# Kernel tuning notes

Measured on AMD Instinct MI355X. Metric: run time of the kernel, lower is better.

## Reference

```python
"""Hybrid autoregressive decoder trunk: 4 residual layers, all mixers causal.

Even layers: pre-RMSNorm -> one combined input projection whose columns are split
between token mixer A (chunked causal gMLP spatial gating, 8 channel groups) and
token mixer B (LongNet-style mixture of dilated sliding-window attentions, 8 heads,
QK-norm, NoPE) -> concat -> one output projection -> residual.
Odd layers: pre-RMSNorm -> token mixer C (chunked gated linear attention, GLA) ->
residual.
Every layer: pre-RMSNorm -> gated MLP with causal depthwise conv (width 3) on the
gate branch -> residual.

Input  x: (BATCH, SEQ, D_MODEL) float32 plus per-layer parameters.
Output   : (BATCH, SEQ, D_MODEL).
"""
import jax, jax.numpy as jnp
from jax import lax

D_MODEL = 1024
BATCH = 4
SEQ = 4096
DEPTH = 4

A_GROUPS = 8
A_GROUP_DIM = 64
A_WIDTH = A_GROUPS * A_GROUP_DIM
A_CHUNK = 128
B_HEADS = 8
B_HEAD_DIM = 64
B_WIDTH = B_HEADS * B_HEAD_DIM
B_BRANCHES = ((128, 1), (512, 4), (2048, 16))
B_BLOCK = 128
C_HEADS = 4
C_DK = 128
C_DV = 256
C_GATE_RANK = 16
C_TAU = 16.0
C_CHUNK = 64
D_FF = 2816
CONV_W = 3

EPS = 1e-6
NEG = -1e30
N_EVEN = (DEPTH + 1) // 2
N_ODD = DEPTH // 2
EVEN_IN = 2 * A_WIDTH + 3 * B_WIDTH
ODD_IN = 2 * C_HEADS * C_DK + 2 * C_HEADS * C_DV + C_GATE_RANK


def rms_norm(x, g):
    xf = x.astype(jnp.float32)
    return xf * lax.rsqrt(jnp.mean(xf * xf, -1, keepdims=True) + EPS) * g.astype(jnp.float32)


def layer_norm(x, g, b):
    xf = x.astype(jnp.float32)
    mu = jnp.mean(xf, -1, keepdims=True)
    xc = xf - mu
    return xc * lax.rsqrt(jnp.mean(xc * xc, -1, keepdims=True) + EPS) * g + b


def causal_dwconv(h, w, b):
    S = h.shape[1]
    hp = jnp.pad(h, ((0, 0), (CONV_W - 1, 0), (0, 0)))
    out = b
    for k in range(CONV_W):
        out = out + hp[:, k:k + S] * w[k]
    return out


def chunked_gmlp(u, v, ln_g, ln_b, w_s, b_s):
    Bn, S, _ = u.shape
    nc = S // A_CHUNK
    vn = layer_norm(v, ln_g, ln_b).reshape(Bn, nc, A_CHUNK, A_GROUPS, A_GROUP_DIM)
    causal = jnp.tril(jnp.ones((A_CHUNK, A_CHUNK), dtype=bool))
    ws = jnp.where(causal[None], w_s.astype(jnp.float32), 0.0)
    mixed = jnp.einsum('gts,bnsgc->bntgc', ws, vn) + b_s.astype(jnp.float32).T[:, :, None]
    return u.astype(jnp.float32) * mixed.reshape(Bn, S, A_WIDTH)


def dilated_branch(q, k, v, window, dilation):
    """q, k, v: (B, H, S, hd) float32. Query t attends to t, t-d, ..., t-window.
    Keys are gathered by stride: positions m*d + r form residue subsequences, on
    which the pattern is a causal band of width window//d, evaluated in 128-blocks
    (current + previous block). Returns normalised output and log-denominator."""
    Bn, H, S, hd = q.shape
    span = dilation * B_BLOCK
    Sp = -(-S // span) * span
    M = Sp // dilation
    nb = M // B_BLOCK
    n_back = window // dilation

    def to_blocks(t):
        t = jnp.pad(t, ((0, 0), (0, 0), (0, Sp - S), (0, 0)))
        t = t.reshape(Bn, H, M, dilation, hd)
        t = jnp.moveaxis(t, 3, 2)
        return t.reshape(Bn, H, dilation, nb, B_BLOCK, hd)

    def band(t):
        tp = jnp.pad(t, ((0, 0), (0, 0), (0, 0), (1, 0), (0, 0), (0, 0)))
        return jnp.concatenate([tp[:, :, :, :-1], tp[:, :, :, 1:]], axis=4)

    qb = to_blocks(q)
    kk = band(to_blocks(k))
    vv = band(to_blocks(v))

    i = jnp.arange(B_BLOCK)[:, None]
    j = jnp.arange(2 * B_BLOCK)[None, :]
    dist = B_BLOCK + i - j
    in_band = (dist >= 0) & (dist <= n_back)
    valid = in_band[None] & ((jnp.arange(nb) > 0)[:, None, None] | (j >= B_BLOCK)[None])

    s = jnp.einsum('bhrnic,bhrnjc->bhrnij', qb, kk) * (hd ** -0.5)
    s = jnp.where(valid, s, NEG)
    m = jnp.max(s, -1, keepdims=True)
    p = jnp.exp(s - m)
    den = jnp.sum(p, -1)
    o = jnp.einsum('bhrnij,bhrnjc->bhrnic', p, vv) / den[..., None]
    lse = m[..., 0] + jnp.log(den)

    def from_blocks(t):
        tail = t.shape[5:]
        t = t.reshape((Bn, H, dilation, M) + tail)
        t = jnp.moveaxis(t, 2, 3).reshape((Bn, H, Sp) + tail)
        return t[:, :, :S]

    return from_blocks(o), from_blocks(lse)


def even_mixer(h, w_in, a_ln_g, a_ln_b, a_ws, a_bs, q_g, k_g, w_out):
    Bn, S, _ = h.shape
    z = h @ w_in
    u, v, q, k, vb = jnp.split(
        z, [A_WIDTH, 2 * A_WIDTH, 2 * A_WIDTH + B_WIDTH, 2 * A_WIDTH + 2 * B_WIDTH], axis=-1)
    a_out = chunked_gmlp(jax.nn.gelu(u, approximate=False), jax.nn.gelu(v, approximate=False),
                         a_ln_g, a_ln_b, a_ws, a_bs)

    def heads(t):
        return t.reshape(Bn, S, B_HEADS, B_HEAD_DIM).transpose(0, 2, 1, 3)

    qh = rms_norm(heads(q), q_g)
    kh = rms_norm(heads(k), k_g)
    vh = heads(vb).astype(jnp.float32)
    outs, lses = [], []
    for window, dilation in B_BRANCHES:
        o_r, l_r = dilated_branch(qh, kh, vh, window, dilation)
        outs.append(o_r)
        lses.append(l_r)
    wts = jax.nn.softmax(jnp.stack(lses), axis=0)
    o = jnp.einsum('rbhs,rbhsc->bhsc', wts, jnp.stack(outs))
    b_out = o.transpose(0, 2, 1, 3).reshape(Bn, S, B_WIDTH)
    return jnp.concatenate([a_out, b_out], axis=-1).astype(h.dtype) @ w_out


def gla_chunked(q, k, v, log_a):
    Bn, H, S, dk = q.shape
    dv = v.shape[-1]
    nc = S // C_CHUNK

    def rs(t):
        return t.reshape(Bn, H, nc, C_CHUNK, t.shape[-1])

    q, k, v, log_a = rs(q), rs(k), rs(v), rs(log_a)
    b = jnp.cumsum(log_a, axis=3)
    b_last = b[:, :, :, -1:]
    q_t = q * jnp.exp(b)
    k_t = k * jnp.exp(-b)
    k_s = k * jnp.exp(b_last - b)
    causal = jnp.tril(jnp.ones((C_CHUNK, C_CHUNK), dtype=bool))
    attn = jnp.where(causal, jnp.einsum('bhnik,bhnjk->bhnij', q_t, k_t), 0.0)
    o_intra = jnp.einsum('bhnij,bhnjv->bhniv', attn, v)
    kv = jnp.einsum('bhnjk,bhnjv->bhnkv', k_s, v)
    decay = jnp.exp(b_last[:, :, :, 0])

    def step(state, inp):
        kv_n, d_n = inp
        return d_n[..., None] * state + kv_n, state

    init = jnp.zeros((Bn, H, dk, dv), jnp.float32)
    _, states = lax.scan(step, init, (jnp.moveaxis(kv, 2, 0), jnp.moveaxis(decay, 2, 0)))
    states = jnp.moveaxis(states, 0, 2)
    o_inter = jnp.einsum('bhnik,bhnkv->bhniv', q_t, states)
    return (o_intra + o_inter).reshape(Bn, H, S, dv)


def gla_mixer(h, w_in, w_a2, b_a, head_g, w_out):
    Bn, S, _ = h.shape
    hk, hv = C_HEADS * C_DK, C_HEADS * C_DV
    z = h @ w_in
    q, k, v, r, ga = jnp.split(z, [hk, 2 * hk, 2 * hk + hv, 2 * hk + 2 * hv], axis=-1)

    def heads(t, dh):
        return t.reshape(Bn, S, C_HEADS, dh).transpose(0, 2, 1, 3).astype(jnp.float32)

    log_a = jax.nn.log_sigmoid((ga @ w_a2 + b_a).astype(jnp.float32)) / C_TAU
    o = gla_chunked(heads(q, C_DK) * (C_DK ** -0.5), heads(k, C_DK), heads(v, C_DV),
                    heads(log_a, C_DK))
    o = rms_norm(o, head_g)
    o = o.transpose(0, 2, 1, 3).reshape(Bn, S, hv) * jax.nn.silu(r.astype(jnp.float32))
    return o.astype(h.dtype) @ w_out


def conv_ffn(h, w_gate, w_up, conv_w, conv_b, w_down):
    g = causal_dwconv(h @ w_gate, conv_w, conv_b)
    return (jax.nn.silu(g) * (h @ w_up)) @ w_down


def setup_inputs(seed: int = 0) -> dict:
    key = jax.random.key(seed)
    ks = iter(jax.random.split(key, 32))

    def nrm(shape, scale):
        return jax.random.normal(next(ks), shape, jnp.float32) * scale

    res = (2 * DEPTH) ** -0.5
    return {
        "x": nrm((BATCH, SEQ, D_MODEL), 1.0),
        "norm_mix_g": 1.0 + nrm((DEPTH, D_MODEL), 0.1),
        "norm_ffn_g": 1.0 + nrm((DEPTH, D_MODEL), 0.1),
        "ev_w_in": nrm((N_EVEN, D_MODEL, EVEN_IN), D_MODEL ** -0.5),
        "ev_a_ln_g": 1.0 + nrm((N_EVEN, A_WIDTH), 0.1),
        "ev_a_ln_b": nrm((N_EVEN, A_WIDTH), 0.02),
        "ev_a_ws": nrm((N_EVEN, A_GROUPS, A_CHUNK, A_CHUNK), A_CHUNK ** -0.5),
        "ev_a_bs": 1.0 + nrm((N_EVEN, A_GROUPS, A_CHUNK), 0.1),
        "ev_q_g": 1.0 + nrm((N_EVEN, B_HEAD_DIM), 0.1),
        "ev_k_g": 1.0 + nrm((N_EVEN, B_HEAD_DIM), 0.1),
        "ev_w_out": nrm((N_EVEN, A_WIDTH + B_WIDTH, D_MODEL), (A_WIDTH + B_WIDTH) ** -0.5 * res),
        "od_w_in": nrm((N_ODD, D_MODEL, ODD_IN), D_MODEL ** -0.5),
        "od_w_a2": nrm((N_ODD, C_GATE_RANK, C_HEADS * C_DK), C_GATE_RANK ** -0.5),
        "od_b_a": nrm((N_ODD, C_HEADS * C_DK), 0.5),
        "od_head_g": 1.0 + nrm((N_ODD, C_DV), 0.1),
        "od_w_out": nrm((N_ODD, C_HEADS * C_DV, D_MODEL), (C_HEADS * C_DV) ** -0.5 * res),
        "ffn_w_gate": nrm((DEPTH, D_MODEL, D_FF), D_MODEL ** -0.5),
        "ffn_w_up": nrm((DEPTH, D_MODEL, D_FF), D_MODEL ** -0.5),
        "ffn_conv_w": nrm((DEPTH, CONV_W, D_FF), CONV_W ** -0.5),
        "ffn_conv_b": nrm((DEPTH, D_FF), 0.02),
        "ffn_w_down": nrm((DEPTH, D_FF, D_MODEL), D_FF ** -0.5 * res),
    }


def reference(x, norm_mix_g, norm_ffn_g,
              ev_w_in, ev_a_ln_g, ev_a_ln_b, ev_a_ws, ev_a_bs, ev_q_g, ev_k_g, ev_w_out,
              od_w_in, od_w_a2, od_b_a, od_head_g, od_w_out,
              ffn_w_gate, ffn_w_up, ffn_conv_w, ffn_conv_b, ffn_w_down):
    for layer in range(DEPTH):
        h = rms_norm(x, norm_mix_g[layer]).astype(x.dtype)
        if layer % 2 == 0:
            e = layer // 2
            mix = even_mixer(h, ev_w_in[e], ev_a_ln_g[e], ev_a_ln_b[e], ev_a_ws[e], ev_a_bs[e],
                             ev_q_g[e], ev_k_g[e], ev_w_out[e])
        else:
            o = layer // 2
            mix = gla_mixer(h, od_w_in[o], od_w_a2[o], od_b_a[o], od_head_g[o], od_w_out[o])
        x = x + mix.astype(x.dtype)
        h = rms_norm(x, norm_ffn_g[layer]).astype(x.dtype)
        x = x + conv_ffn(h, ffn_w_gate[layer], ffn_w_up[layer], ffn_conv_w[layer],
                         ffn_conv_b[layer], ffn_w_down[layer]).astype(x.dtype)
    return x
```

## Files before the change

### kernel.hip

```cpp
#include <hip/hip_runtime.h>
#include <cstdio>
#include <cstdint>

#define LAS __attribute__((address_space(3)))
#define GAS __attribute__((address_space(1)))
typedef unsigned short bf16_t;
typedef short bf16x8 __attribute__((ext_vector_type(8)));
typedef float f32x4 __attribute__((ext_vector_type(4)));
typedef float f32x2 __attribute__((ext_vector_type(2)));
typedef unsigned u32x4 __attribute__((ext_vector_type(4)));
typedef unsigned u32x2 __attribute__((ext_vector_type(2)));

constexpr int D = 1024, BATCH = 4, SEQ = 4096, M = BATCH * SEQ, DEPTH = 4;
constexpr int EV_N = 2560, OD_N = 3072, OD_NSRC = 3088, FF = 2816, GU_N = 2 * FF;
constexpr float EPS = 1e-6f;

constexpr size_t MiB = 1u << 20;
constexpr size_t WS_CTL = 0, CTL_ZERO_BYTES = 1 * MiB;
constexpr size_t WS_RSQ = 1 * MiB;
constexpr size_t WS_LNP = 2 * MiB;
constexpr size_t WS_GA = 3 * MiB;
constexpr size_t WS_HALO = 4 * MiB;
constexpr size_t WS_FIXP = 6 * MiB;
constexpr size_t WS_FIXU = 8 * MiB;
constexpr size_t WS_SMALLW = 10 * MiB;
constexpr size_t WS_WMIX = 12 * MiB;
constexpr size_t OFF_EVIN = 0, OFF_EVOUT = 10 * MiB, OFF_ODIN = 14 * MiB, OFF_ODOUT = 26 * MiB;
constexpr size_t WS_WFFN = 42 * MiB;
constexpr size_t OFF_WDOWN = 11 * MiB;
constexpr size_t WS_XB = 60 * MiB;
constexpr size_t WS_Z = 92 * MiB;
constexpr size_t WS_AUX = 188 * MiB;
constexpr size_t WS_END = 252 * MiB;
constexpr int CW_BAR = 4096;

constexpr int NWAVES = 8;
__device__ __forceinline__ unsigned f2bf(float f) { unsigned u = __builtin_bit_cast(unsigned, f); return (u + 0x7fffu + ((u >> 16) & 1u)) >> 16; }
__device__ __forceinline__ unsigned pk2(float lo, float hi) { return f2bf(lo) | (f2bf(hi) << 16); }
__device__ __forceinline__ float bf2f(unsigned short h) { return __builtin_bit_cast(float, (unsigned)h << 16); }
typedef __bf16 bf2_t __attribute__((ext_vector_type(2)));
__device__ __forceinline__ unsigned cvt_pk_bf16(float lo, float hi) { const bf2_t r = __builtin_convertvector((f32x2){lo, hi}, bf2_t); return __builtin_bit_cast(unsigned, r); }
__device__ __forceinline__ float silu_f(float x) { return x * __builtin_amdgcn_rcpf(1.0f + __expf(-x)); }
__device__ __forceinline__ f32x2 gelu_pk(f32x2 v) {
    const f32x2 av = __builtin_elementwise_abs(v), d = av * 0.2316418882f + 1.0f;
    f32x2 t; t.x = __builtin_amdgcn_rcpf(d.x); t.y = __builtin_amdgcn_rcpf(d.y);
    f32x2 q = t * 0.5307027145f + (-0.7265760135f); q = q * t + 0.7107068705f; q = q * t + (-0.142248368f); q = q * t + 0.127414796f; q = q * t;
    const f32x2 s = (v * v) * (-0.72134752044f);
    f32x2 e; e.x = __builtin_amdgcn_exp2f(s.x); e.y = __builtin_amdgcn_exp2f(s.y);
    const f32x2 m = v * (q * e), r = v - m;
    f32x2 o; o.x = v.x < 0.f ? m.x : r.x; o.y = v.y < 0.f ? m.y : r.y; return o;
}
__device__ __forceinline__ f32x4 gelu4(f32x4 v) { f32x2 a = gelu_pk((f32x2){v[0], v[1]}), b = gelu_pk((f32x2){v[2], v[3]}); return (f32x4){a.x, a.y, b.x, b.y}; }
__device__ __forceinline__ float sum4(f32x4 v) { return (v[0] + v[1]) + (v[2] + v[3]); }
__device__ __forceinline__ float dot4(f32x4 v) { return (v[0] * v[0] + v[1] * v[1]) + (v[2] * v[2] + v[3] * v[3]); }
__device__ __forceinline__ u32x4 pack8(f32x4 a, f32x4 b) { u32x4 w; w.x = cvt_pk_bf16(a[0], a[1]); w.y = cvt_pk_bf16(a[2], a[3]); w.z = cvt_pk_bf16(b[0], b[1]); w.w = cvt_pk_bf16(b[2], b[3]); return w; }

namespace pg8 {
constexpr int BM = 256, BK = 64, HALF = 128, HTB = HALF * BK * 2, STAGE_BYTES = 8 * HTB, NXCD = 8, WGM = 8;
__host__ __device__ __forceinline__ int lds_byte(int r, int c) { const int st = (r >> 4) * 2 + (c >> 5), rr = r & 15, cc = c & 31, ob = rr * 64 + cc * 2; return st * 1024 + (ob ^ (((ob >> 9) & 1) << 5)); }
__host__ __device__ __forceinline__ void stage_rc(int b, int& R, int& C) { const int st = b / 1024, sb = b % 1024, swz = sb ^ (((sb >> 9) & 1) << 5); R = (st >> 1) * 16 + swz / 64; C = (st & 1) * 32 + (swz % 64) / 2; }
__host__ __device__ __forceinline__ int perm32(int rho) { const int n = rho >> 4, i = rho & 15; return 8 * (i >> 2) + 4 * n + (i & 3); }
struct Unit { int pm, pn; };
struct Gemm { const bf16_t* A; const bf16_t* Bt; int M, N, K, lda; };
struct StaticOrder {
    int nM, nN, nwg, G, c;
    __device__ void init(int M_, int N_, int G_, int c_) { nM = M_ / BM; nN = N_ / BM; nwg = nM * nN; G = G_; c = c_; }
    __device__ bool next(int i, Unit& u) const {
        const long L = (long)i * G + c; if (L >= nwg) return false;
        int wgid = (int)L; { const int q = nwg / NXCD, r = nwg % NXCD, xcd = wgid % NXCD, off = wgid / NXCD; wgid = (xcd < r ? xcd * (q + 1) : r * (q + 1) + (xcd - r) * q) + off; }
        const int nig = WGM * nN, gid = wgid / nig, fm = gid * WGM, gsz = (nM - fm) < WGM ? (nM - fm) : WGM;
        u.pm = fm + ((wgid % nig) % gsz); u.pn = (wgid % nig) / gsz; return true;
    }
};
template <class Epi>
__device__ __forceinline__ void gemm_phase(LAS unsigned char* lds, const Gemm g, const StaticOrder& S, const Epi& E, const int tid) {
    const int wid = __builtin_amdgcn_readfirstlane(tid >> 6), lane = tid & 63, wr = wid >> 2, wc = wid & 3, fr = lane & 15, fq = lane >> 4;
    const int K = g.K, nt = K / BK, lda = g.lda;
    unsigned voffA[2], voffB[2];
#pragma unroll
    for (int i = 0; i < 2; ++i) { int R, C; stage_rc(tid * 16 + i * 8192, R, C); const int Rb = (R & ~31) + perm32(R & 31);
        voffA[i] = (unsigned)(R * lda + C) * 2u; voffB[i] = (unsigned)(Rb * K + C) * 2u; }
    const size_t kstep = (size_t)(BK * 2);
    const size_t hstepA = (size_t)HALF * lda * 2, hstepB = (size_t)HALF * K * 2;
    const size_t tstepA = 2 * hstepA, tstepB = 2 * hstepB;
    const unsigned ldsw = (unsigned)wid * 1024u;
    const int aoff = lds_byte(wr * 64 + fr, fq * 8), boff = lds_byte(wc * 32 + fr, fq * 8);
#define PG8_SA(b, h) (((b) * 2 + (h)) * HTB)
#define PG8_SB(b, h) ((4 + (b) * 2 + (h)) * HTB)
#define PG8_STAGE(bufoff, gbase, voff) do { _Pragma("unroll") for (int _i = 0; _i < 2; ++_i) \
        __builtin_amdgcn_global_load_lds((const unsigned*)((const char*)(gbase) + (voff)[_i]), (LAS unsigned*)(lds + (bufoff) + ldsw + _i * 8192), 16, 0, 0); } while (0)
#define PG8_LDA(dst, b, h) do { _Pragma("unroll") for (int m = 0; m < 4; ++m) _Pragma("unroll") for (int k = 0; k < 2; ++k) dst[m][k] = *(const LAS bf16x8*)(lds + PG8_SA(b, h) + aoff + m * 2048 + k * 1024); } while (0)
#define PG8_LDB(dst, b, h) do { _Pragma("unroll") for (int n = 0; n < 2; ++n) _Pragma("unroll") for (int k = 0; k < 2; ++k) dst[n][k] = *(const LAS bf16x8*)(lds + PG8_SB(b, h) + boff + n * 2048 + k * 1024); } while (0)
#define PG8_MMA(ai, bj, At, Bt) do { __builtin_amdgcn_s_setprio(1); _Pragma("unroll") for (int m = 0; m < 4; ++m) _Pragma("unroll") for (int n = 0; n < 2; ++n) _Pragma("unroll") for (int k = 0; k < 2; ++k) \
        acc[ai][bj][m][n] = __builtin_amdgcn_mfma_f32_16x16x32_bf16(Bt[n][k], At[m][k], acc[ai][bj][m][n], 0, 0, 0); __builtin_amdgcn_s_setprio(0); } while (0)
#define PG8_WAIT_V(n) asm volatile("s_waitcnt vmcnt(" #n ")" ::: "memory")
#define PG8_WAIT_L(n) asm volatile("s_waitcnt lgkmcnt(" #n ")" ::: "memory")
#define PG8_BAR __builtin_amdgcn_s_barrier()
#define PG8_SCHED __builtin_amdgcn_sched_barrier(0)
    Unit cur, nxt; int ui = 0;
    if (!S.next(0, cur)) return;
    f32x4 acc[2][2][4][2];
#pragma unroll
    for (int a = 0; a < 2; ++a)
#pragma unroll
        for (int b = 0; b < 2; ++b)
#pragma unroll
            for (int m = 0; m < 4; ++m)
#pragma unroll
                for (int n = 0; n < 2; ++n) acc[a][b][m][n] = (f32x4){0.f, 0.f, 0.f, 0.f};
    bf16x8 At[4][2], B0[2][2], B1[2][2];
    const char* cA = (const char*)g.A + (size_t)cur.pm * tstepA; const char* cB = (const char*)g.Bt + (size_t)cur.pn * tstepB;
    PG8_STAGE(PG8_SB(0, 0), cB, voffB); PG8_STAGE(PG8_SB(0, 1), cB + hstepB, voffB); PG8_STAGE(PG8_SA(0, 0), cA, voffA); PG8_STAGE(PG8_SA(0, 1), cA + hstepA, voffA);
    if (wr == 1) PG8_BAR;
    PG8_WAIT_V(2); PG8_BAR;
    PG8_STAGE(PG8_SB(1, 0), cB + kstep, voffB); PG8_STAGE(PG8_SA(1, 0), cA + kstep, voffA); PG8_STAGE(PG8_SB(1, 1), cB + hstepB + kstep, voffB);
    PG8_WAIT_V(6); PG8_BAR;
    for (;;) {
        const bool has_next = S.next(ui + 1, nxt);
        const char* nA = has_next ? (const char*)g.A + (size_t)nxt.pm * tstepA : cA; const char* nB = has_next ? (const char*)g.Bt + (size_t)nxt.pn * tstepB : cB;
        for (int t = 0; t < nt; t += 2) {
            const bool last = (t == nt - 2);
            const char* a1 = cA + (size_t)(t + 1) * kstep;
            const char* a2 = last ? nA : cA + (size_t)(t + 2) * kstep; const char* b2 = last ? nB : cB + (size_t)(t + 2) * kstep;
            const char* a3 = a2 + kstep; const char* b3 = b2 + kstep;
            PG8_LDB(B0, 0, 0); PG8_LDB(B1, 0, 1); PG8_SCHED; PG8_LDA(At, 0, 0); PG8_STAGE(PG8_SA(1, 1), a1 + hstepA, voffA);
            PG8_WAIT_V(8); PG8_WAIT_L(0); PG8_BAR; PG8_MMA(0, 0, At, B0); PG8_MMA(0, 1, At, B1); PG8_BAR; PG8_SCHED;
            PG8_LDA(At, 0, 1); PG8_STAGE(PG8_SB(0, 0), b2, voffB); PG8_STAGE(PG8_SB(0, 1), b2 + hstepB, voffB); PG8_STAGE(PG8_SA(0, 0), a2, voffA);
            PG8_WAIT_V(8); PG8_WAIT_L(0); PG8_BAR; PG8_MMA(1, 0, At, B0); PG8_MMA(1, 1, At, B1); PG8_BAR; PG8_SCHED;
            PG8_LDB(B0, 1, 0); PG8_LDB(B1, 1, 1); PG8_SCHED; PG8_LDA(At, 1, 0); PG8_STAGE(PG8_SA(0, 1), a2 + hstepA, voffA);
            PG8_WAIT_V(8); PG8_WAIT_L(0); PG8_BAR; PG8_MMA(0, 0, At, B0); PG8_MMA(0, 1, At, B1); PG8_BAR; PG8_SCHED;
            PG8_LDA(At, 1, 1); PG8_STAGE(PG8_SB(1, 0), b3, voffB); PG8_STAGE(PG8_SB(1, 1), b3 + hstepB, voffB); PG8_STAGE(PG8_SA(1, 0), a3, voffA);
            PG8_WAIT_V(8); PG8_WAIT_L(0); PG8_BAR; PG8_MMA(1, 0, At, B0); PG8_MMA(1, 1, At, B1); PG8_BAR; PG8_SCHED;
        }
        if (wr == 0) PG8_BAR;
        E(acc, cur, wr, wc, fr, fq);
        if (!has_next) break;
#pragma unroll
        for (int a = 0; a < 2; ++a)
#pragma unroll
            for (int b = 0; b < 2; ++b)
#pragma unroll
                for (int m = 0; m < 4; ++m)
#pragma unroll
                    for (int n = 0; n < 2; ++n) acc[a][b][m][n] = (f32x4){0.f, 0.f, 0.f, 0.f};
        cur = nxt; cA = nA; cB = nB; ++ui;
        if (wr == 1) PG8_BAR;
    }
    PG8_WAIT_V(0);
    PG8_BAR;
#undef PG8_SA
#undef PG8_SB
#undef PG8_STAGE
#undef PG8_LDA
#undef PG8_LDB
#undef PG8_MMA
#undef PG8_WAIT_V
#undef PG8_WAIT_L
#undef PG8_BAR
#undef PG8_SCHED
}
}
using pg8::Unit;

__device__ __forceinline__ void row_rstd(const float* rsq, int rowb, int fq, float (&rs)[2][4]) {
#pragma unroll
    for (int ai = 0; ai < 2; ++ai)
#pragma unroll
        for (int m = 0; m < 4; ++m) {
            const int row = rowb + ai * 128 + m * 16;
            const f32x4 p = *(const f32x4*)(rsq + (size_t)row * 16 + 4 * fq);
            float s = sum4(p); s += __shfl_xor(s, 16); s += __shfl_xor(s, 32);
            rs[ai][m] = rsqrtf(s * (1.0f / 1024.0f) + EPS);
        }
}

struct EpiEvenIn {
    bf16_t* Z; const float* rsq; float* lnp; const float* qg; const float* kg;
    __device__ __forceinline__ void operator()(const f32x4 (&acc)[2][2][4][2], const Unit& u, int wr, int wc, int fr, int fq) const {
        asm volatile("" : "+v"(fr), "+v"(fq));
        const int rowb = u.pm * 256 + wr * 64 + fr, kind = u.pn >> 1;
        float rs[2][4]; row_rstd(rsq, rowb, fq, rs);
        if (kind == 1 || kind == 3) {
            const float* g = (kind == 1) ? qg : kg; const float sc = (kind == 1) ? 0.125f : 1.0f;
            f32x4 gv[2][2];
#pragma unroll
            for (int bj = 0; bj < 2; ++bj)
#pragma unroll
                for (int n = 0; n < 2; ++n) gv[bj][n] = *(const f32x4*)(g + 32 * bj + 8 * fq + 4 * n) * sc;
#pragma unroll
            for (int ai = 0; ai < 2; ++ai)
#pragma unroll
                for (int m = 0; m < 4; ++m) {
                    float ss = 0.f;
#pragma unroll
                    for (int bj = 0; bj < 2; ++bj)
#pragma unroll
                        for (int n = 0; n < 2; ++n) ss += dot4(acc[ai][bj][m][n]);
                    ss += __shfl_xor(ss, 16); ss += __shfl_xor(ss, 32);
                    const float r = rs[ai][m], rh = rsqrtf(ss * r * r * (1.0f / 64.0f) + EPS) * r;
                    bf16_t* rowp = Z + (size_t)(rowb + ai * 128 + m * 16) * EV_N + u.pn * 256 + 64 * wc + 8 * fq;
#pragma unroll
                    for (int bj = 0; bj < 2; ++bj) *(u32x4*)(rowp + 32 * bj) = pack8(acc[ai][bj][m][0] * rh * gv[bj][0], acc[ai][bj][m][1] * rh * gv[bj][1]);
                }
        } else {
#pragma unroll
            for (int ai = 0; ai < 2; ++ai)
#pragma unroll
                for (int m = 0; m < 4; ++m) {
                    const float r = rs[ai][m]; const int row = rowb + ai * 128 + m * 16;
                    bf16_t* rowp = Z + (size_t)row * EV_N + u.pn * 256 + 32 * wc + 8 * fq;
                    float s1 = 0.f, s2 = 0.f;
#pragma unroll
                    for (int bj = 0; bj < 2; ++bj) {
                        f32x4 v0 = acc[ai][bj][m][0] * r, v1 = acc[ai][bj][m][1] * r;
                        if (kind != 4) { v0 = gelu4(v0); v1 = gelu4(v1); }
                        if (kind == 2) { s1 += sum4(v0) + sum4(v1); s2 += dot4(v0) + dot4(v1); }
                        *(u32x4*)(rowp + 128 * bj) = pack8(v0, v1);
                    }
                    if (kind == 2) {
                        s1 += __shfl_xor(s1, 16); s1 += __shfl_xor(s1, 32); s2 += __shfl_xor(s2, 16); s2 += __shfl_xor(s2, 32);
                        if (fq == 0) *(f32x2*)(lnp + ((size_t)row * 8 + (u.pn & 1) * 4 + wc) * 2) = (f32x2){s1, s2};
                    }
                }
        }
    }
};

struct EpiOddIn {
    bf16_t* Z; const float* rsq;
    __device__ __forceinline__ void operator()(const f32x4 (&acc)[2][2][4][2], const Unit& u, int wr, int wc, int fr, int fq) const {
        asm volatile("" : "+v"(fr), "+v"(fq));
        const int rowb = u.pm * 256 + wr * 64 + fr;
        float rs[2][4]; row_rstd(rsq, rowb, fq, rs);
        const float sc = (u.pn < 2) ? 0.08838834764831845f : 1.0f; const bool act = (u.pn >= 8);
#pragma unroll
        for (int ai = 0; ai < 2; ++ai)
#pragma unroll
            for (int m = 0; m < 4; ++m) {
                const float r = rs[ai][m] * sc;
                bf16_t* rowp = Z + (size_t)(rowb + ai * 128 + m * 16) * OD_N + u.pn * 256 + 32 * wc + 8 * fq;
#pragma unroll
                for (int bj = 0; bj < 2; ++bj) {
                    f32x4 v0 = acc[ai][bj][m][0] * r, v1 = acc[ai][bj][m][1] * r;
                    if (act) {
#pragma unroll
                        for (int e = 0; e < 4; ++e) { v0[e] = silu_f(v0[e]); v1[e] = silu_f(v1[e]); }
                    }
                    *(u32x4*)(rowp + 128 * bj) = pack8(v0, v1);
                }
            }
    }
};

struct EpiRes {
    const float* xin; float* xout; bf16_t* xb; float* rsq;
    __device__ __forceinline__ void operator()(const f32x4 (&acc)[2][2][4][2], const Unit& u, int wr, int wc, int fr, int fq) const {
        asm volatile("" : "+v"(fr), "+v"(fq));
        const int rowb = u.pm * 256 + wr * 64 + fr;
#pragma unroll
        for (int ai = 0; ai < 2; ++ai)
#pragma unroll
            for (int m = 0; m < 4; ++m) {
                const int row = rowb + ai * 128 + m * 16; const size_t off = (size_t)row * D + u.pn * 256 + 32 * wc + 8 * fq;
                float ss = 0.f;
#pragma unroll
                for (int bj = 0; bj < 2; ++bj) {
                    const f32x4 o0 = *(const f32x4*)(xin + off + 128 * bj) + acc[ai][bj][m][0], o1 = *(const f32x4*)(xin + off + 128 * bj + 4) + acc[ai][bj][m][1];
                    *(f32x4*)(xout + off + 128 * bj) = o0; *(f32x4*)(xout + off + 128 * bj + 4) = o1;
                    *(u32x4*)(xb + off + 128 * bj) = pack8(o0, o1);
                    ss += dot4(o0) + dot4(o1);
                }
                ss += __shfl_xor(ss, 16); ss += __shfl_xor(ss, 32);
                if (fq == 0) rsq[(size_t)row * 16 + u.pn * 4 + wc] = ss;
            }
    }
};

#define DPP_MOV(old, src, ctrl, bc) __builtin_bit_cast(float, __builtin_amdgcn_update_dpp(__builtin_bit_cast(int, (float)(old)), __builtin_bit_cast(int, (float)(src)), (ctrl), 0xf, 0xf, (bc)))

struct EpiF1 {
    bf16_t* H; const float* rsq; const float* cw; const float* cb; float* halo; float* fixp; float* fixu; LAS float* ldsx;
    __device__ __forceinline__ void operator()(const f32x4 (&acc)[2][2][4][2], const Unit& u, int wr, int wc, int fr, int fq) const {
        asm volatile("" : "+v"(fr), "+v"(fq));
        const int rowb = u.pm * 256 + wr * 64 + fr, ch0 = u.pn * 128 + 32 * wc + 8 * fq, lc = 32 * wc + 8 * fq;
        float rs[2][4]; row_rstd(rsq, rowb, fq, rs);
        f32x4 w0[2], w1[2], w2[2], bb[2];
#pragma unroll
        for (int n = 0; n < 2; ++n) { w0[n] = *(const f32x4*)(cw + ch0 + 4 * n); w1[n] = *(const f32x4*)(cw + FF + ch0 + 4 * n); w2[n] = *(const f32x4*)(cw + 2 * FF + ch0 + 4 * n); bb[n] = *(const f32x4*)(cb + ch0 + 4 * n); }
        if (fr >= 14) {
#pragma unroll
            for (int ai = 0; ai < 2; ++ai)
#pragma unroll
                for (int n = 0; n < 2; ++n) {
                    const f32x4 gvl = acc[ai][0][3][n] * rs[ai][3];
                    *(LAS f32x4*)(ldsx + ((ai * 2 + wr) * 2 + (fr - 14)) * 128 + lc + 4 * n) = gvl;
                    if (ai == 1 && wr == 1) *(f32x4*)(halo + ((size_t)u.pm * 2 + (fr - 14)) * FF + ch0 + 4 * n) = gvl;
                }
        }
        asm volatile("s_waitcnt lgkmcnt(0)" ::: "memory"); __builtin_amdgcn_s_barrier(); asm volatile("" ::: "memory");
        const bool fix = (u.pm & 15) != 0;
#pragma unroll
        for (int ai = 0; ai < 2; ++ai) {
            const int blk = ai * 2 + wr;
            f32x4 pv[2];
#pragma unroll
            for (int n = 0; n < 2; ++n) {
                pv[n] = (f32x4){0.f, 0.f, 0.f, 0.f};
                if (blk > 0 && fr >= 14) pv[n] = *(const LAS f32x4*)(ldsx + ((blk - 1) * 2 + (fr - 14)) * 128 + lc + 4 * n);
            }
#pragma unroll
            for (int m = 0; m < 4; ++m) {
                const float r = rs[ai][m]; const int row = rowb + ai * 128 + m * 16;
                f32x4 hv[2], pre[2], upv[2], cur[2];
#pragma unroll
                for (int n = 0; n < 2; ++n) {
                    cur[n] = acc[ai][0][m][n] * r; upv[n] = acc[ai][1][m][n] * r;
#pragma unroll
                    for (int e = 0; e < 4; ++e) {
                        const float c = cur[n][e], p = pv[n][e];
                        const float t1 = DPP_MOV(0.f, p, 0x10F, true);
                        const float g1 = DPP_MOV(t1, c, 0x111, false);
                        const float t2 = DPP_MOV(0.f, p, 0x10E, true);
                        const float g2 = DPP_MOV(t2, c, 0x112, false);
                        const float pr = bb[n][e] + w2[n][e] * c + w1[n][e] * g1 + w0[n][e] * g2;
                        pre[n][e] = pr; hv[n][e] = silu_f(pr) * upv[n][e];
                    }
                }
                *(u32x4*)(H + (size_t)row * FF + ch0) = pack8(hv[0], hv[1]);
                if (fix && blk == 0 && m == 0 && fr < 2) {
#pragma unroll
                    for (int n = 0; n < 2; ++n) { *(f32x4*)(fixp + ((size_t)u.pm * 2 + fr) * FF + ch0 + 4 * n) = pre[n]; *(f32x4*)(fixu + ((size_t)u.pm * 2 + fr) * FF + ch0 + 4 * n) = upv[n]; }
                }
                pv[0] = cur[0]; pv[1] = cur[1];
            }
        }
    }
};

#define XB_TMO      128
#define XB_XCNT(j)  (256  + 64 * (j))
#define XB_XSUB(j)  (1280 + 64 * (j))
#define XB_XGEN(j)  (2304 + 64 * (j))
#define XB_TOP      3328
#define XB_TOPGEN   3392
#define XCD_BAR_WORDS 3456
#define XB_SPIN_CAP (1u << 18)
__device__ __forceinline__ unsigned xb_ld(unsigned* p)              { return __hip_atomic_load(p, __ATOMIC_RELAXED, __HIP_MEMORY_SCOPE_AGENT); }
__device__ __forceinline__ unsigned xb_add(unsigned* p, unsigned v) { return __hip_atomic_fetch_add(p, v, __ATOMIC_RELAXED, __HIP_MEMORY_SCOPE_AGENT); }
__device__ __forceinline__ unsigned xb_xcc_id() { return (unsigned)__builtin_amdgcn_s_getreg((3 << 11) | 20) & 0xFu; }
#define XB_SPIN(cond, bar) do { unsigned _sp = 0; while (cond) { __builtin_amdgcn_s_sleep(1); \
    if ((++_sp & 255u) == 0u) { if (xb_ld(&(bar)[XB_TMO])) break; if (_sp > XB_SPIN_CAP) { atomicAdd(&(bar)[XB_TMO], 1u); break; } } } } while (0)
struct XcdBarrier { unsigned* bar; unsigned x; volatile LAS unsigned* st; };
__device__ __forceinline__ XcdBarrier xcd_barrier_post(unsigned* bar, volatile LAS unsigned* st) {
    XcdBarrier b; b.bar = bar; b.x = xb_xcc_id(); b.st = st;
    if (threadIdx.x == 0) (void)xb_add(&bar[XB_XCNT(b.x)], 1u);
    return b;
}
__device__ __forceinline__ void xcd_barrier_complete(unsigned* bar, unsigned x, unsigned& nloc, unsigned& nx) {
    const unsigned G = gridDim.x * gridDim.y * gridDim.z;
    unsigned sum, cnt, mine, sp = 0u;
    for (;;) {
        sum = 0u; cnt = 0u; mine = 0u;
#pragma unroll
        for (unsigned j = 0; j < 16; ++j) { const unsigned c = xb_ld(&bar[XB_XCNT(j)]); sum += c; cnt += (c > 0u) ? 1u : 0u; mine = (j == x) ? c : mine; }
        if (sum == G) break;
        __builtin_amdgcn_s_sleep(1);
        if ((++sp & 255u) == 0u) { if (xb_ld(&bar[XB_TMO])) break; if (sp > XB_SPIN_CAP) { atomicAdd(&bar[XB_TMO], 1u); break; } }
    }
    nloc = mine > 0u ? mine : 1u; nx = cnt > 0u ? cnt : 1u;
}
__device__ __forceinline__ void xcd_barrier(const XcdBarrier& b) {
    asm volatile("s_waitcnt vmcnt(0)" ::: "memory");
    __syncthreads();
    if (threadIdx.x == 0) {
        unsigned* bar = b.bar;
        __builtin_amdgcn_s_waitcnt(0);
        unsigned nloc = b.st[0], nx = b.st[1];
        if (nloc == 0u) { xcd_barrier_complete(bar, b.x, nloc, nx); b.st[0] = nloc; b.st[1] = nx; }
        const unsigned old = xb_add(&bar[XB_XSUB(b.x)], 1u);
        const unsigned gen = old / nloc;
        if (old + 1u == (gen + 1u) * nloc) {
            __builtin_amdgcn_fence(__ATOMIC_RELEASE, "agent");
            asm volatile("s_waitcnt vmcnt(0)" ::: "memory");
            const unsigned og = xb_add(&bar[XB_TOP], 1u);
            const unsigned tg = og / nx;
            if (og + 1u == (tg + 1u) * nx) xb_add(&bar[XB_TOPGEN], 1u);
            else XB_SPIN(xb_ld(&bar[XB_TOPGEN]) == tg, bar);
            __builtin_amdgcn_fence(__ATOMIC_ACQUIRE, "agent");
            xb_add(&bar[XB_XGEN(b.x)], 1u);
            asm volatile("s_waitcnt vmcnt(0)" ::: "memory");
        } else {
            XB_SPIN(xb_ld(&bar[XB_XGEN(b.x)]) == gen, bar);
            __builtin_amdgcn_fence(__ATOMIC_ACQUIRE, "agent");
            asm volatile("s_waitcnt vmcnt(0)" ::: "memory");
        }
    }
    __syncthreads();
}

__device__ __forceinline__ void transpose_item(const float* W, int ldw, int col0, const float* gk, bf16_t* WT, int K, int dstrow0, int k0, LAS float* scr, int lane) {
#pragma unroll 8
    for (int i = 0; i < 32; ++i) { const int kk = 2 * i + (lane >> 5); float v = W[(size_t)(k0 + kk) * ldw + col0 + (lane & 31)]; if (gk) v *= gk[k0 + kk]; scr[kk * 33 + (lane & 31)] = v; }
    asm volatile("s_waitcnt lgkmcnt(0)" ::: "memory");
    const int c = lane & 7;
#pragma unroll
    for (int j = 0; j < 4; ++j) { const int n = (lane >> 3) + 8 * j; const LAS float* s = scr + (8 * c) * 33 + n;
        u32x4 o; o.x = pk2(s[0 * 33], s[1 * 33]); o.y = pk2(s[2 * 33], s[3 * 33]); o.z = pk2(s[4 * 33], s[5 * 33]); o.w = pk2(s[6 * 33], s[7 * 33]);
        *(u32x4*)(WT + (size_t)(dstrow0 + n) * K + k0 + 8 * c) = o; }
    asm volatile("s_waitcnt lgkmcnt(0)" ::: "memory");
}
__device__ __forceinline__ void conv_item(const float* W, const float* W2, int ldw, int K, int Ndst, const float* gk, bf16_t* WT, int map, int item, LAS float* scr, int lane) {
    const int nblk = Ndst / 32, kb = item / nblk, nb = item % nblk, dstrow0 = 32 * nb;
    const float* src = W; int col0 = dstrow0;
    if (map == 1) {
        const int pn = nb >> 3, j = nb & 7, bj = j >> 2, wc = j & 3, kind = pn >> 1, zc = 256 * pn + 64 * wc + 32 * bj;
        if (kind == 1) col0 = 1024 + (zc - 512);
        else if (kind == 2) col0 = 512 + (dstrow0 - 1024);
        else if (kind == 3) col0 = 1536 + (zc - 1536);
    } else if (map == 2) {
        const int pn = nb >> 3, j = nb & 7, bj = j >> 2;
        col0 = 128 * pn + 32 * (j & 3); src = bj ? W2 : W;
    }
    transpose_item(src, ldw, col0, gk, WT, K, dstrow0, 64 * kb, scr, lane);
}


__device__ __forceinline__ void ph_gmlp_simple(LAS unsigned char* lds, bf16_t* Z, const float* LNP, const float* ln_g, const float* ln_b, const float* wsp, const float* bsp, int tid, int G) {
    LAS float* vn = (LAS float*)lds;
    for (int item = blockIdx.x; item < (M / 128) * 8; item += G) {
        const int chunk = item >> 3, g = item & 7, m0 = chunk * 128;
        for (int idx = tid; idx < 128 * 64; idx += NWAVES * 64) {
            const int s = idx >> 6, c = idx & 63; const size_t row = m0 + s;
            float s1 = 0.f, s2 = 0.f;
            for (int k = 0; k < 8; ++k) { s1 += LNP[(row * 8 + k) * 2]; s2 += LNP[(row * 8 + k) * 2 + 1]; }
            const float mean = s1 * (1.f / 512.f), var = s2 * (1.f / 512.f) - mean * mean, rstd = rsqrtf(var + EPS);
            const float gv = bf2f(Z[row * EV_N + 1024 + 64 * g + c]);
            vn[idx] = (gv - mean) * rstd * ln_g[64 * g + c] + ln_b[64 * g + c];
        }
        __syncthreads();
        for (int idx = tid; idx < 128 * 64; idx += NWAVES * 64) {
            const int t = idx >> 6, c = idx & 63; const size_t row = m0 + t;
            float a = bsp[g * 128 + t];
            const float* wr = wsp + ((size_t)g * 128 + t) * 128;
            for (int s2 = 0; s2 <= t; ++s2) a += wr[s2] * vn[s2 * 64 + c];
            const float gu = bf2f(Z[row * EV_N + 64 * g + c]);
            Z[row * EV_N + 64 * g + c] = (bf16_t)f2bf(gu * a);
        }
        __syncthreads();
    }
}
__device__ __forceinline__ void ph_attn_simple(bf16_t* Z, int gw, int NGW, int lane) {
    for (int wv = gw; wv < M * 8; wv += NGW) {
        const int m = wv >> 3, h = wv & 7, t = m & (SEQ - 1), mb = m - t;
        const float q = bf2f(Z[(size_t)m * EV_N + 512 + 64 * h + lane]);
        float ms[3], ls[3], os[3];
#pragma unroll
        for (int r = 0; r < 3; ++r) {
            const int dil = (r == 0) ? 1 : (r == 1) ? 4 : 16;
            float mx = -1e30f, l = 0.f, o = 0.f;
            for (int j = 0; j <= 128; ++j) {
                const int tk = t - j * dil; if (tk < 0) break;
                const size_t kr = (size_t)(mb + tk) * EV_N;
                float sc = q * bf2f(Z[kr + 1536 + 64 * h + lane]);
#pragma unroll
                for (int o2 = 1; o2 < 64; o2 <<= 1) sc += __shfl_xor(sc, o2);
                const float mn = fmaxf(mx, sc), al = __expf(mx - mn), p = __expf(sc - mn);
                l = l * al + p; o = o * al + p * bf2f(Z[kr + 2048 + 64 * h + lane]); mx = mn;
            }
            ms[r] = mx; ls[r] = l; os[r] = o / l;
        }
        const float l0 = ms[0] + __logf(ls[0]), l1 = ms[1] + __logf(ls[1]), l2 = ms[2] + __logf(ls[2]);
        const float mm = fmaxf(l0, fmaxf(l1, l2)), e0 = __expf(l0 - mm), e1 = __expf(l1 - mm), e2 = __expf(l2 - mm), inv = 1.f / (e0 + e1 + e2);
        Z[(size_t)m * EV_N + 512 + 64 * h + lane] = (bf16_t)f2bf((e0 * os[0] + e1 * os[1] + e2 * os[2]) * inv);
    }
}
__device__ __forceinline__ void ph_ga_simple(const float* X, const float* RSQ, const float* gmix, const float* w_in, float* GA, int gw, int NGW, int lane) {
    for (int m = gw; m < M; m += NGW) {
        float acc[16];
#pragma unroll
        for (int j = 0; j < 16; ++j) acc[j] = 0.f;
        for (int i = 0; i < 16; ++i) {
            const int k = i * 64 + lane; const float xv = X[(size_t)m * D + k] * gmix[k];
            const f32x4* wr = (const f32x4*)(w_in + (size_t)k * OD_NSRC + 3072);
#pragma unroll
            for (int j4 = 0; j4 < 4; ++j4) { const f32x4 w = wr[j4]; acc[4 * j4] += xv * w[0]; acc[4 * j4 + 1] += xv * w[1]; acc[4 * j4 + 2] += xv * w[2]; acc[4 * j4 + 3] += xv * w[3]; }
        }
        float s = 0.f;
        for (int j = 0; j < 16; ++j) s += RSQ[(size_t)m * 16 + j];
        const float rstd = rsqrtf(s * (1.f / 1024.f) + EPS);
#pragma unroll
        for (int j = 0; j < 16; ++j) {
            float v = acc[j];
#pragma unroll
            for (int o = 1; o < 64; o <<= 1) v += __shfl_xor(v, o);
            if (lane == j) GA[(size_t)m * 16 + j] = v * rstd;
        }
    }
}
__device__ __forceinline__ void ph_gla_simple(LAS unsigned char* lds, const bf16_t* Z, const float* GA, const float* w_a2, const float* b_a, float* ORAW, int tid, int G) {
    LAS float* sa = (LAS float*)lds; LAS float* sk = sa + 256; LAS float* sq = sk + 256;
    for (int item = blockIdx.x; item < 16; item += G) {
        const int b = item >> 2, h = item & 3, v = tid;
        float S[128];
#pragma unroll
        for (int k = 0; k < 128; ++k) S[k] = 0.f;
        float wa[16]; float ba = 0.f;
#pragma unroll
        for (int j = 0; j < 16; ++j) wa[j] = 0.f;
        if (v < 128) {
#pragma unroll
            for (int j = 0; j < 16; ++j) wa[j] = w_a2[j * 512 + h * 128 + v];
            ba = b_a[h * 128 + v]; }
        for (int t = 0; t < SEQ; ++t) {
            const size_t m = (size_t)b * SEQ + t; const int buf = (t & 1) * 128;
            if (v < 128) {
                float xg = ba;
#pragma unroll
                for (int j = 0; j < 16; ++j) xg += GA[m * 16 + j] * wa[j];
                const float ls = fminf(xg, 0.f) - log1pf(__expf(-fabsf(xg)));
                sa[buf + v] = __expf(ls * (1.f / 16.f));
                sk[buf + v] = bf2f(Z[m * OD_N + 512 + 128 * h + v]);
                sq[buf + v] = bf2f(Z[m * OD_N + 128 * h + v]);
            }
            __syncthreads();
            if (v < 256) {
                const float vv = bf2f(Z[m * OD_N + 1024 + 256 * h + v]);
                float o = 0.f;
#pragma unroll
                for (int k = 0; k < 128; ++k) { S[k] = sa[buf + k] * S[k] + sk[buf + k] * vv; o += sq[buf + k] * S[k]; }
                ORAW[m * 1024 + 256 * h + v] = o;
            }
        }
        __syncthreads();
    }
}
__device__ __forceinline__ void ph_gla_post_simple(bf16_t* Z, const float* ORAW, const float* head_g, int gw, int NGW, int lane) {
    for (int wv = gw; wv < M * 4; wv += NGW) {
        const int m = wv >> 2, h = wv & 3;
        const f32x4 o = *(const f32x4*)(ORAW + (size_t)m * 1024 + 256 * h + 4 * lane);
        float ss = dot4(o);
#pragma unroll
        for (int k = 1; k < 64; k <<= 1) ss += __shfl_xor(ss, k);
        const float rstd = rsqrtf(ss * (1.f / 256.f) + EPS);
        const f32x4 hg = *(const f32x4*)(head_g + 4 * lane);
        bf16_t* sr = Z + (size_t)m * OD_N + 2048 + 256 * h + 4 * lane;
        bf16_t* dst = Z + (size_t)m * OD_N + 1024 + 256 * h + 4 * lane;
        u32x2 w; w.x = pk2(o[0] * rstd * hg[0] * bf2f(sr[0]), o[1] * rstd * hg[1] * bf2f(sr[1])); w.y = pk2(o[2] * rstd * hg[2] * bf2f(sr[2]), o[3] * rstd * hg[3] * bf2f(sr[3]));
        *(u32x2*)dst = w;
    }
}


typedef short s16x4 __attribute__((ext_vector_type(4)));
__device__ __forceinline__ bf16x8 tr_pair(const LAS unsigned char* p0, const LAS unsigned char* p1) {
    const s16x4 lo = __builtin_amdgcn_ds_read_tr16_b64_v4i16((LAS s16x4*)p0), hi = __builtin_amdgcn_ds_read_tr16_b64_v4i16((LAS s16x4*)p1);
    return __builtin_shufflevector(lo, hi, 0, 1, 2, 3, 4, 5, 6, 7);
}
constexpr int AT_KSTR = 144, AT_VSTR = 160, AT_VOFF = 256 * AT_KSTR;
__device__ __forceinline__ void attn_item(LAS unsigned char* lds, bf16_t* Z, const int dlog, const int idx, const bool final, bf16_t* Pout, float* Lout,
                                          const bf16_t* P1, const bf16_t* P2, const float* L1, const float* L2, const int tid) {
    const int lane = tid & 63, w = __builtin_amdgcn_readfirstlane(tid >> 6), fr = lane & 15, g = lane >> 4;
    const int nbl = 5 - dlog, bh = idx >> 5, b = bh >> 3, h = bh & 7, rn = idx & 31, r = rn >> nbl, n = rn & ((1 << nbl) - 1);
    const size_t mb = (size_t)b * SEQ;
#pragma unroll
    for (int pass = 0; pass < 4; ++pass) {
        const int row = pass * 64 + (tid >> 3), ch = tid & 7, tok = (((128 * (n - 1) + row)) << dlog) + r;
        u32x4 kv = (u32x4){0u, 0u, 0u, 0u}, vv = (u32x4){0u, 0u, 0u, 0u};
        if (tok >= 0) { const bf16_t* src = Z + (mb + tok) * EV_N + 64 * h + 8 * ch; kv = *(const u32x4*)(src + 1536); vv = *(const u32x4*)(src + 2048); }
        *(LAS u32x4*)(lds + row * AT_KSTR + 16 * ch) = kv;
        *(LAS u32x4*)(lds + AT_VOFF + row * AT_VSTR + 16 * ch) = vv;
    }
    const int tq = ((128 * n + 16 * w + fr) << dlog) + r;
    const bf16_t* qp = Z + (mb + tq) * EV_N + 512 + 64 * h;
    const bf16x8 q0 = *(const bf16x8*)(qp + 8 * g), q1 = *(const bf16x8*)(qp + 32 + 8 * g);
    __syncthreads();
    f32x4 st[9];
#pragma unroll
    for (int kt = 0; kt < 9; ++kt) {
        const LAS unsigned char* kr = lds + (16 * w + 16 * kt + fr) * AT_KSTR + 16 * g;
        const bf16x8 a0 = *(const LAS bf16x8*)kr, a1 = *(const LAS bf16x8*)(kr + 64);
        f32x4 c = (f32x4){0.f, 0.f, 0.f, 0.f};
        c = __builtin_amdgcn_mfma_f32_16x16x32_bf16(a0, q0, c, 0, 0, 0);
        c = __builtin_amdgcn_mfma_f32_16x16x32_bf16(a1, q1, c, 0, 0, 0);
        st[kt] = c;
    }
    float mx = -1e30f;
#pragma unroll
    for (int kt = 0; kt < 9; ++kt) {
        const bool tv = (n > 0) || (kt >= 8 - w);
#pragma unroll
        for (int e = 0; e < 4; ++e) {
            const int jj = 4 * g + e;
            bool ok = tv; if (kt == 0) ok = ok && (jj >= fr); if (kt == 8) ok = ok && (jj <= fr);
            const float sv = ok ? st[kt][e] : -1e30f; st[kt][e] = sv; mx = fmaxf(mx, sv);
        }
    }
    mx = fmaxf(mx, __shfl_xor(mx, 16)); mx = fmaxf(mx, __shfl_xor(mx, 32));
    float l = 0.f;
#pragma unroll
    for (int kt = 0; kt < 9; ++kt)
#pragma unroll
        for (int e = 0; e < 4; ++e) { const float p = __expf(st[kt][e] - mx); st[kt][e] = p; l += p; }
    l += __shfl_xor(l, 16); l += __shfl_xor(l, 32);
    f32x4 ot[4];
#pragma unroll
    for (int dt = 0; dt < 4; ++dt) ot[dt] = (f32x4){0.f, 0.f, 0.f, 0.f};
    const int qq = fr >> 2, pp = fr & 3;
#pragma unroll
    for (int ks2 = 0; ks2 < 5; ++ks2) {
        const int T0 = 2 * ks2, T1 = (ks2 < 4) ? 2 * ks2 + 1 : 2 * ks2;
        u32x4 pb; pb.x = cvt_pk_bf16(st[T0][0], st[T0][1]); pb.y = cvt_pk_bf16(st[T0][2], st[T0][3]);
        if (ks2 < 4) { pb.z = cvt_pk_bf16(st[T1][0], st[T1][1]); pb.w = cvt_pk_bf16(st[T1][2], st[T1][3]); } else { pb.z = 0u; pb.w = 0u; }
        const bf16x8 bfrag = __builtin_bit_cast(bf16x8, pb);
        const LAS unsigned char* v0 = lds + AT_VOFF + (16 * w + 16 * T0 + 4 * g + qq) * AT_VSTR + 8 * pp;
        const LAS unsigned char* v1 = lds + AT_VOFF + (16 * w + 16 * T1 + 4 * g + qq) * AT_VSTR + 8 * pp;
#pragma unroll
        for (int dt = 0; dt < 4; ++dt) ot[dt] = __builtin_amdgcn_mfma_f32_16x16x32_bf16(tr_pair(v0 + 32 * dt, v1 + 32 * dt), bfrag, ot[dt], 0, 0, 0);
    }
    const float inv = 1.0f / l, lse = mx + __logf(l);
    if (!final) {
        bf16_t* op = Pout + (mb + tq) * 512 + 64 * h + 4 * g;
#pragma unroll
        for (int dt = 0; dt < 4; ++dt) { u32x2 o; o.x = cvt_pk_bf16(ot[dt][0] * inv, ot[dt][1] * inv); o.y = cvt_pk_bf16(ot[dt][2] * inv, ot[dt][3] * inv); *(u32x2*)(op + 16 * dt) = o; }
        if (g == 0) Lout[(mb + tq) * 8 + h] = lse;
    } else {
        const float l1 = L1[(mb + tq) * 8 + h], l2 = L2[(mb + tq) * 8 + h];
        const float mm = fmaxf(lse, fmaxf(l1, l2)), e0 = __expf(lse - mm), e1 = __expf(l1 - mm), e2 = __expf(l2 - mm), rs = 1.0f / (e0 + e1 + e2);
        const float w0 = e0 * rs * inv, w1 = e1 * rs, w2 = e2 * rs;
        const bf16_t* p1 = P1 + (mb + tq) * 512 + 64 * h + 4 * g; const bf16_t* p2 = P2 + (mb + tq) * 512 + 64 * h + 4 * g;
        bf16_t* op = Z + (mb + tq) * EV_N + 512 + 64 * h + 4 * g;
#pragma unroll
        for (int dt = 0; dt < 4; ++dt) {
            const u32x2 a = *(const u32x2*)(p1 + 16 * dt), c = *(const u32x2*)(p2 + 16 * dt);
            const float r0 = w0 * ot[dt][0] + w1 * bf2f((unsigned short)(a.x & 0xffffu)) + w2 * bf2f((unsigned short)(c.x & 0xffffu));
            const float r1 = w0 * ot[dt][1] + w1 * bf2f((unsigned short)(a.x >> 16)) + w2 * bf2f((unsigned short)(c.x >> 16));
            const float r2 = w0 * ot[dt][2] + w1 * bf2f((unsigned short)(a.y & 0xffffu)) + w2 * bf2f((unsigned short)(c.y & 0xffffu));
            const float r3 = w0 * ot[dt][3] + w1 * bf2f((unsigned short)(a.y >> 16)) + w2 * bf2f((unsigned short)(c.y >> 16));
            u32x2 o; o.x = cvt_pk_bf16(r0, r1); o.y = cvt_pk_bf16(r2, r3); *(u32x2*)(op + 16 * dt) = o;
        }
    }
    __syncthreads();
}
constexpr int GM_STR = 160;
__device__ __forceinline__ void gmlp_item(LAS unsigned char* lds, bf16_t* Z, const float* LNP, const float* ln_g, const float* ln_b, const bf16_t* Wbf, const float* bs, const int item, const int tid) {
    const int lane = tid & 63, w = __builtin_amdgcn_readfirstlane(tid >> 6), fr = lane & 15, g4 = lane >> 4;
    const int chunk = item >> 3, g = item & 7, m0 = chunk * 128;
    {
        const int s = tid >> 2, c0 = (tid & 3) * 16; const size_t row = m0 + s;
        float s1 = 0.f, s2 = 0.f;
#pragma unroll
        for (int k = 0; k < 4; ++k) { const f32x4 p = *(const f32x4*)(LNP + row * 16 + 4 * k); s1 += p[0] + p[2]; s2 += p[1] + p[3]; }
        const float mean = s1 * (1.f / 512.f), var = s2 * (1.f / 512.f) - mean * mean, rstd = rsqrtf(var + EPS);
        const bf16_t* gp = Z + row * EV_N + 1024 + 64 * g + c0;
#pragma unroll
        for (int hh = 0; hh < 2; ++hh) {
            const u32x4 raw = *(const u32x4*)(gp + 8 * hh);
            const f32x4 la = *(const f32x4*)(ln_g + 64 * g + c0 + 8 * hh), lb = *(const f32x4*)(ln_g + 64 * g + c0 + 8 * hh + 4);
            const f32x4 ba = *(const f32x4*)(ln_b + 64 * g + c0 + 8 * hh), bb = *(const f32x4*)(ln_b + 64 * g + c0 + 8 * hh + 4);
            f32x4 x0, x1;
            x0[0] = bf2f((unsigned short)(raw.x & 0xffffu)); x0[1] = bf2f((unsigned short)(raw.x >> 16)); x0[2] = bf2f((unsigned short)(raw.y & 0xffffu)); x0[3] = bf2f((unsigned short)(raw.y >> 16));
            x1[0] = bf2f((unsigned short)(raw.z & 0xffffu)); x1[1] = bf2f((unsigned short)(raw.z >> 16)); x1[2] = bf2f((unsigned short)(raw.w & 0xffffu)); x1[3] = bf2f((unsigned short)(raw.w >> 16));
            x0 = (x0 - mean) * rstd * la + ba; x1 = (x1 - mean) * rstd * lb + bb;
            *(LAS u32x4*)(lds + s * GM_STR + (c0 + 8 * hh) * 2) = pack8(x0, x1);
        }
    }
    __syncthreads();
    f32x4 acc[4];
#pragma unroll
    for (int ct = 0; ct < 4; ++ct) acc[ct] = (f32x4){0.f, 0.f, 0.f, 0.f};
    const int t = 16 * w + fr, qq = fr >> 2, pp = fr & 3;
    const bf16_t* wrow = Wbf + ((size_t)g * 128 + t) * 128 + 8 * g4;
#pragma unroll
    for (int ks = 0; ks < 4; ++ks) {
        if (32 * ks <= 16 * w + 15) {
            const bf16x8 bfr = *(const bf16x8*)(wrow + 32 * ks);
            const LAS unsigned char* a0 = lds + (32 * ks + 8 * g4 + qq) * GM_STR + 8 * pp;
#pragma unroll
            for (int ct = 0; ct < 4; ++ct) acc[ct] = __builtin_amdgcn_mfma_f32_16x16x32_bf16(tr_pair(a0 + 32 * ct, a0 + 4 * GM_STR + 32 * ct), bfr, acc[ct], 0, 0, 0);
        }
    }
    const float bias = bs[g * 128 + t];
    bf16_t* up = Z + (size_t)(m0 + t) * EV_N + 64 * g + 4 * g4;
#pragma unroll
    for (int ct = 0; ct < 4; ++ct) {
        const u32x2 a = *(const u32x2*)(up + 16 * ct);
        u32x2 o; o.x = cvt_pk_bf16(bf2f((unsigned short)(a.x & 0xffffu)) * (acc[ct][0] + bias), bf2f((unsigned short)(a.x >> 16)) * (acc[ct][1] + bias));
        o.y = cvt_pk_bf16(bf2f((unsigned short)(a.y & 0xffffu)) * (acc[ct][2] + bias), bf2f((unsigned short)(a.y >> 16)) * (acc[ct][3] + bias));
        *(u32x2*)(up + 16 * ct) = o;
    }
    __syncthreads();
}


constexpr int GL_GAL = 0, GL_SEG = 4096, GL_A = 8192;
constexpr int G1_KSSTR = 144, G1_V = GL_A + 128 * G1_KSSTR, GL_VSTR = 544;
constexpr int G3_QSTR = 272, G3_KT = GL_A + 64 * G3_QSTR, G3_V = G3_KT + 64 * G3_QSTR, G3_SSQ = G3_V + 64 * GL_VSTR;
__device__ __forceinline__ void gla_decay(LAS unsigned char* lds, const float* GA, const float* w_a2, const float* b_a, const int h, const size_t m0, const int tid, float (&bl)[2][8], float (&tot)[2]) {
    LAS float* gal = (LAS float*)(lds + GL_GAL); LAS float* seg = (LAS float*)(lds + GL_SEG);
    const int kp = tid & 63, s8 = tid >> 6;
    if (tid < 256) *(LAS f32x4*)(gal + 4 * tid) = *(const f32x4*)(GA + m0 * 16 + 4 * tid);
    float wa[2][16], ba[2];
#pragma unroll
    for (int c = 0; c < 2; ++c) {
#pragma unroll
        for (int j = 0; j < 16; ++j) wa[c][j] = w_a2[j * 512 + 128 * h + 2 * kp + c];
        ba[c] = b_a[128 * h + 2 * kp + c]; }
    __syncthreads();
    float run[2] = {0.f, 0.f};
#pragma unroll
    for (int i = 0; i < 8; ++i) {
        const LAS f32x4* gr = (const LAS f32x4*)(gal + (8 * s8 + i) * 16);
        const f32x4 g0 = gr[0], g1 = gr[1], g2 = gr[2], g3 = gr[3];
#pragma unroll
        for (int c = 0; c < 2; ++c) {
            float x = ba[c];
#pragma unroll
            for (int j = 0; j < 4; ++j) x += g0[j] * wa[c][j] + g1[j] * wa[c][4 + j] + g2[j] * wa[c][8 + j] + g3[j] * wa[c][12 + j];
            const float ls = fminf(x, 0.f) - __logf(1.0f + __expf(-fabsf(x)));
            run[c] += ls * (1.0f / 16.0f); bl[c][i] = run[c];
        }
    }
    *(LAS f32x2*)(seg + s8 * 128 + 2 * kp) = (f32x2){run[0], run[1]};
    __syncthreads();
    float pre[2] = {0.f, 0.f}; tot[0] = 0.f; tot[1] = 0.f;
#pragma unroll
    for (int q = 0; q < 8; ++q) { const f32x2 sv = *(const LAS f32x2*)(seg + q * 128 + 2 * kp); if (q < s8) { pre[0] += sv.x; pre[1] += sv.y; } tot[0] += sv.x; tot[1] += sv.y; }
#pragma unroll
    for (int i = 0; i < 8; ++i) { bl[0][i] += pre[0]; bl[1][i] += pre[1]; }
}
__device__ __forceinline__ void gla_stage_v(LAS unsigned char* vl, const bf16_t* Z, const int h, const size_t m0, const int tid) {
#pragma unroll
    for (int p = 0; p < 4; ++p) { const int idx = p * 512 + tid, t = idx >> 5, ch = idx & 31;
        *(LAS u32x4*)(vl + t * GL_VSTR + 16 * ch) = *(const u32x4*)(Z + (m0 + t) * OD_N + 1024 + 256 * h + 8 * ch); }
}
__device__ __forceinline__ void gla_g1_item(LAS unsigned char* lds, const bf16_t* Z, const float* GA, const float* w_a2, const float* b_a, bf16_t* KVT, float* DEC, const int item, const int tid) {
    const int lane = tid & 63, w = __builtin_amdgcn_readfirstlane(tid >> 6), fr = lane & 15, g = lane >> 4;
    const int bh = item >> 6, n = item & 63, h = bh & 3; const size_t m0 = (size_t)(bh >> 2) * SEQ + 64 * n;
    float bl[2][8], tot[2];
    gla_decay(lds, GA, w_a2, b_a, h, m0, tid, bl, tot);
    const int kp = tid & 63, s8 = tid >> 6;
    {
        float ks[2][8];
#pragma unroll
        for (int i = 0; i < 8; ++i) {
            const unsigned kk = *(const unsigned*)(Z + (m0 + 8 * s8 + i) * OD_N + 512 + 128 * h + 2 * kp);
            ks[0][i] = bf2f((unsigned short)(kk & 0xffffu)) * __expf(tot[0] - bl[0][i]); ks[1][i] = bf2f((unsigned short)(kk >> 16)) * __expf(tot[1] - bl[1][i]);
        }
#pragma unroll
        for (int c = 0; c < 2; ++c)
            *(LAS u32x4*)(lds + GL_A + (2 * kp + c) * G1_KSSTR + 16 * s8) = pack8((f32x4){ks[c][0], ks[c][1], ks[c][2], ks[c][3]}, (f32x4){ks[c][4], ks[c][5], ks[c][6], ks[c][7]});
        if (s8 == 0) *(f32x2*)(DEC + (size_t)item * 128 + 2 * kp) = (f32x2){__expf(tot[0]), __expf(tot[1])};
    }
    gla_stage_v(lds + G1_V, Z, h, m0, tid);
    __syncthreads();
    const LAS unsigned char* ar = lds + GL_A + (16 * w + fr) * G1_KSSTR + 16 * g;
    const bf16x8 a0 = *(const LAS bf16x8*)ar, a1 = *(const LAS bf16x8*)(ar + 64);
    const int qq = fr >> 2, pp = fr & 3;
    const LAS unsigned char* vb = lds + G1_V + (8 * g + qq) * GL_VSTR + 8 * pp;
    bf16_t* outp = KVT + (size_t)item * 32768 + (size_t)fr * 128 + 16 * w + 4 * g;
#pragma unroll
    for (int vt = 0; vt < 16; ++vt) {
        f32x4 c = (f32x4){0.f, 0.f, 0.f, 0.f};
        c = __builtin_amdgcn_mfma_f32_16x16x32_bf16(a0, tr_pair(vb + 32 * vt, vb + 4 * GL_VSTR + 32 * vt), c, 0, 0, 0);
        c = __builtin_amdgcn_mfma_f32_16x16x32_bf16(a1, tr_pair(vb + 32 * GL_VSTR + 32 * vt, vb + 36 * GL_VSTR + 32 * vt), c, 0, 0, 0);
        u32x2 o; o.x = cvt_pk_bf16(c[0], c[1]); o.y = cvt_pk_bf16(c[2], c[3]);
        *(u32x2*)(outp + (size_t)vt * 16 * 128) = o;
    }
    __syncthreads();
}
__device__ __forceinline__ void gla_scan(bf16_t* KVT, const float* DEC, const int tid, const int G) {
    for (int gid = blockIdx.x * (NWAVES * 64) + tid; gid < 16 * 8192; gid += G * NWAVES * 64) {
        const int bh = gid >> 13, off = (gid & 8191) * 4, k4 = gid & 31;
        bf16_t* p = KVT + (size_t)bh * 64 * 32768 + off; const float* dp = DEC + (size_t)bh * 64 * 128 + 4 * k4;
        f32x4 S = (f32x4){0.f, 0.f, 0.f, 0.f};
        for (int n0 = 0; n0 < 64; n0 += 8) {
            u32x2 kv[8]; f32x4 dc[8];
#pragma unroll
            for (int i = 0; i < 8; ++i) { kv[i] = *(const u32x2*)(p + (size_t)(n0 + i) * 32768); dc[i] = *(const f32x4*)(dp + (n0 + i) * 128); }
#pragma unroll
            for (int i = 0; i < 8; ++i) {
                u32x2 o; o.x = cvt_pk_bf16(S[0], S[1]); o.y = cvt_pk_bf16(S[2], S[3]);
                *(u32x2*)(p + (size_t)(n0 + i) * 32768) = o;
                S[0] = dc[i][0] * S[0] + bf2f((unsigned short)(kv[i].x & 0xffffu)); S[1] = dc[i][1] * S[1] + bf2f((unsigned short)(kv[i].x >> 16));
                S[2] = dc[i][2] * S[2] + bf2f((unsigned short)(kv[i].y & 0xffffu)); S[3] = dc[i][3] * S[3] + bf2f((unsigned short)(kv[i].y >> 16));
            }
        }
    }
}
__device__ __forceinline__ void gla_g3_item(LAS unsigned char* lds, bf16_t* Z, const float* GA, const float* w_a2, const float* b_a, const bf16_t* KVT, const float* head_g, const int item, const int tid) {
    const int lane = tid & 63, w = __builtin_amdgcn_readfirstlane(tid >> 6), fr = lane & 15, g = lane >> 4;
    const int bh = item >> 6, n = item & 63, h = bh & 3; const size_t m0 = (size_t)(bh >> 2) * SEQ + 64 * n;
    float bl[2][8], tot[2];
    gla_decay(lds, GA, w_a2, b_a, h, m0, tid, bl, tot);
    const int kp = tid & 63, s8 = tid >> 6;
#pragma unroll
    for (int i = 0; i < 8; ++i) {
        const int t = 8 * s8 + i;
        const unsigned qv = *(const unsigned*)(Z + (m0 + t) * OD_N + 128 * h + 2 * kp), kv = *(const unsigned*)(Z + (m0 + t) * OD_N + 512 + 128 * h + 2 * kp);
        const float e0 = __expf(bl[0][i]), e1 = __expf(bl[1][i]), f0 = __expf(-bl[0][i]), f1 = __expf(-bl[1][i]);
        *(LAS unsigned*)(lds + GL_A + t * G3_QSTR + 4 * kp) = cvt_pk_bf16(bf2f((unsigned short)(qv & 0xffffu)) * e0, bf2f((unsigned short)(qv >> 16)) * e1);
        *(LAS unsigned*)(lds + G3_KT + t * G3_QSTR + 4 * kp) = cvt_pk_bf16(bf2f((unsigned short)(kv & 0xffffu)) * f0, bf2f((unsigned short)(kv >> 16)) * f1);
    }
    gla_stage_v(lds + G3_V, Z, h, m0, tid);
    __syncthreads();
    u32x4 pb[4][2];
#pragma unroll
    for (int tt = 0; tt < 4; ++tt) {
        bf16x8 qf[4];
#pragma unroll
        for (int ks = 0; ks < 4; ++ks) qf[ks] = *(const LAS bf16x8*)(lds + GL_A + (16 * tt + fr) * G3_QSTR + 64 * ks + 16 * g);
        u32x2 pk[4];
#pragma unroll
        for (int jt = 0; jt < 4; ++jt) {
            if (jt <= tt) {
                f32x4 c = (f32x4){0.f, 0.f, 0.f, 0.f};
#pragma unroll
                for (int ks = 0; ks < 4; ++ks) c = __builtin_amdgcn_mfma_f32_16x16x32_bf16(*(const LAS bf16x8*)(lds + G3_KT + (16 * jt + fr) * G3_QSTR + 64 * ks + 16 * g), qf[ks], c, 0, 0, 0);
                if (jt == tt) {
#pragma unroll
                    for (int e = 0; e < 4; ++e) c[e] = (4 * g + e <= fr) ? c[e] : 0.f;
                }
                pk[jt].x = cvt_pk_bf16(c[0], c[1]); pk[jt].y = cvt_pk_bf16(c[2], c[3]);
            } else { pk[jt].x = 0u; pk[jt].y = 0u; }
        }
        pb[tt][0] = (u32x4){pk[0].x, pk[0].y, pk[1].x, pk[1].y}; pb[tt][1] = (u32x4){pk[2].x, pk[2].y, pk[3].x, pk[3].y};
    }
    const int qq = fr >> 2, pp = fr & 3;
    f32x4 acc[2][4];
    float ssq[4] = {0.f, 0.f, 0.f, 0.f};
#pragma unroll
    for (int vi = 0; vi < 2; ++vi) {
        const int vt = 2 * w + vi;
        bf16x8 sf[4];
        const bf16_t* sp = KVT + (size_t)item * 32768 + (size_t)(16 * vt + fr) * 128 + 8 * g;
#pragma unroll
        for (int ks = 0; ks < 4; ++ks) sf[ks] = *(const bf16x8*)(sp + 32 * ks);
        const LAS unsigned char* vb = lds + G3_V + (4 * g + qq) * GL_VSTR + 32 * vt + 8 * pp;
        const bf16x8 va = tr_pair(vb, vb + 16 * GL_VSTR), vc = tr_pair(vb + 32 * GL_VSTR, vb + 48 * GL_VSTR);
#pragma unroll
        for (int tt = 0; tt < 4; ++tt) {
            f32x4 c = (f32x4){0.f, 0.f, 0.f, 0.f};
#pragma unroll
            for (int ks = 0; ks < 4; ++ks) c = __builtin_amdgcn_mfma_f32_16x16x32_bf16(sf[ks], *(const LAS bf16x8*)(lds + GL_A + (16 * tt + fr) * G3_QSTR + 64 * ks + 16 * g), c, 0, 0, 0);
            c = __builtin_amdgcn_mfma_f32_16x16x32_bf16(va, __builtin_bit_cast(bf16x8, pb[tt][0]), c, 0, 0, 0);
            if (tt >= 2) c = __builtin_amdgcn_mfma_f32_16x16x32_bf16(vc, __builtin_bit_cast(bf16x8, pb[tt][1]), c, 0, 0, 0);
            acc[vi][tt] = c; ssq[tt] += dot4(c);
        }
    }
    LAS float* sl = (LAS float*)(lds + G3_SSQ);
#pragma unroll
    for (int tt = 0; tt < 4; ++tt) { float v = ssq[tt]; v += __shfl_xor(v, 16); v += __shfl_xor(v, 32); if (g == 0) sl[w * 64 + 16 * tt + fr] = v; }
    __syncthreads();
#pragma unroll
    for (int tt = 0; tt < 4; ++tt) {
        float tsum = 0.f;
#pragma unroll
        for (int q = 0; q < 8; ++q) tsum += sl[q * 64 + 16 * tt + fr];
        const float rstd = rsqrtf(tsum * (1.0f / 256.0f) + EPS);
#pragma unroll
        for (int vi = 0; vi < 2; ++vi) {
            const int vc0 = 32 * w + 16 * vi + 4 * g;
            const f32x4 hg = *(const f32x4*)(head_g + vc0);
            bf16_t* row = Z + (m0 + 16 * tt + fr) * OD_N + 256 * h + vc0;
            const u32x2 sr = *(const u32x2*)(row + 2048);
            const f32x4 c = acc[vi][tt];
            u32x2 o; o.x = cvt_pk_bf16(c[0] * rstd * hg[0] * bf2f((unsigned short)(sr.x & 0xffffu)), c[1] * rstd * hg[1] * bf2f((unsigned short)(sr.x >> 16)));
            o.y = cvt_pk_bf16(c[2] * rstd * hg[2] * bf2f((unsigned short)(sr.y & 0xffffu)), c[3] * rstd * hg[3] * bf2f((unsigned short)(sr.y >> 16)));
            *(u32x2*)(row + 1024) = o;
        }
    }
    __syncthreads();
}
__device__ __forceinline__ void ga_group(LAS unsigned char* lds, const bf16_t* XB, const float* RSQ, const bf16_t* WGA, float* GA, const int grp, const int tid) {
    const int lane = tid & 63, w = __builtin_amdgcn_readfirstlane(tid >> 6), fr = lane & 15, g = lane >> 4, tt = w & 3, kh = w >> 2;
    const bf16_t* ap = XB + (size_t)(64 * grp + 16 * tt + fr) * D + 512 * kh + 8 * g; const bf16_t* bp = WGA + (size_t)fr * D + 512 * kh + 8 * g;
    f32x4 c = (f32x4){0.f, 0.f, 0.f, 0.f};
#pragma unroll 4
    for (int ks = 0; ks < 16; ++ks) c = __builtin_amdgcn_mfma_f32_16x16x32_bf16(*(const bf16x8*)(ap + 32 * ks), *(const bf16x8*)(bp + 32 * ks), c, 0, 0, 0);
    LAS float* pl = (LAS float*)lds;
#pragma unroll
    for (int e = 0; e < 4; ++e) pl[(kh * 64 + 16 * tt + 4 * g + e) * 16 + fr] = c[e];
    __syncthreads();
    for (int i = tid; i < 64 * 16; i += NWAVES * 64) {
        const int t = i >> 4; const size_t row = (size_t)64 * grp + t;
        float s = 0.f;
#pragma unroll
        for (int q = 0; q < 4; ++q) s += sum4(*(const f32x4*)(RSQ + row * 16 + 4 * q));
        GA[row * 16 + (i & 15)] = (pl[i] + pl[1024 + i]) * rsqrtf(s * (1.0f / 1024.0f) + EPS);
    }
    __syncthreads();
}

constexpr int RING_BYTES = 131072, LDSCTL_OFF = RING_BYTES, MISC_OFF = LDSCTL_OFF + 320, LDSX_OFF = RING_BYTES + 1024, LDS_BYTES = 147456;
constexpr int NPHASE = 1 + 8 * DEPTH;
struct Args { const float* in[21]; float* out; unsigned char* ws; int ph_lo, ph_hi, li, pad; };

__global__ void __launch_bounds__(NWAVES * 64, 2) mega(Args args) {
    extern __shared__ __attribute__((aligned(16))) unsigned char lds_raw[];
    LAS unsigned char* lds = (LAS unsigned char*)lds_raw;
    volatile LAS unsigned* MISC = (volatile LAS unsigned*)(lds + MISC_OFF);
    const int G = gridDim.x;
    unsigned* ctl = (unsigned*)(args.ws + WS_CTL);
    for (int u = threadIdx.x; u < (LDS_BYTES - LDSCTL_OFF) / 4; u += NWAVES * 64) ((LAS unsigned*)(lds + LDSCTL_OFF))[u] = 0u;
    __syncthreads();
    XcdBarrier bar = xcd_barrier_post(ctl + CW_BAR + args.li * XCD_BAR_WORDS, MISC + 8);

    typedef const float* cfp_t;
    const __attribute__((address_space(4))) cfp_t* inp0 = (const __attribute__((address_space(4))) cfp_t*)__builtin_amdgcn_kernarg_segment_ptr();

    bool first = true;
    for (int ph = args.ph_lo; ph < args.ph_hi; ++ph) {
        if (ph > 0) { const int L_ = (ph - 1) >> 3, sub_ = (ph - 1) & 7; if ((L_ & 1) == 0 && sub_ == 3) continue; }
        if (!first) xcd_barrier(bar);
        first = false;
        const __attribute__((address_space(4))) cfp_t* inp = inp0; asm volatile("" : "+s"(inp));
        unsigned char* ws = args.ws; asm volatile("" : "+s"(ws));
        int tid = threadIdx.x; asm volatile("" : "+v"(tid));
        const int lane = tid & 63, wave = __builtin_amdgcn_readfirstlane(tid >> 6);
        const int gw = blockIdx.x * NWAVES + wave, NGW = G * NWAVES;
        LAS float* scr = (LAS float*)(lds + wave * 16384);
        float* X = args.out; asm volatile("" : "+s"(X));
        bf16_t* XB = (bf16_t*)(ws + WS_XB); bf16_t* Z = (bf16_t*)(ws + WS_Z);
        float* RSQ = (float*)(ws + WS_RSQ); float* LNP = (float*)(ws + WS_LNP);
        float* HALO = (float*)(ws + WS_HALO); float* FIXP = (float*)(ws + WS_FIXP); float* FIXU = (float*)(ws + WS_FIXU);
        bf16_t* WGU = (bf16_t*)(ws + WS_WFFN); bf16_t* WDN = (bf16_t*)(ws + WS_WFFN + OFF_WDOWN);
        if (ph == 0) {
            constexpr int I_EVIN = 16 * (EV_N / 32), I_SQ = 16 * 32, I_ODIN = 16 * (OD_N / 32);
            constexpr int PER = I_EVIN + I_SQ + I_ODIN + I_SQ;
            for (int it = gw; it < 2 * PER; it += NGW) {
                const int e = it / PER; int r = it % PER;
                if (r < I_EVIN) { conv_item(inp[3] + (size_t)e * D * EV_N, nullptr, EV_N, D, EV_N, inp[1] + (size_t)(2 * e) * D, (bf16_t*)(ws + WS_WMIX + OFF_EVIN) + (size_t)e * EV_N * D, 1, r, scr, lane); continue; } r -= I_EVIN;
                if (r < I_SQ) { conv_item(inp[10] + (size_t)e * D * D, nullptr, D, D, D, nullptr, (bf16_t*)(ws + WS_WMIX + OFF_EVOUT) + (size_t)e * D * D, 0, r, scr, lane); continue; } r -= I_SQ;
                if (r < I_ODIN) { conv_item(inp[11] + (size_t)e * D * OD_NSRC, nullptr, OD_NSRC, D, OD_N, inp[1] + (size_t)(2 * e + 1) * D, (bf16_t*)(ws + WS_WMIX + OFF_ODIN) + (size_t)e * OD_N * D, 0, r, scr, lane); continue; } r -= I_ODIN;
                conv_item(inp[15] + (size_t)e * D * D, nullptr, D, D, D, nullptr, (bf16_t*)(ws + WS_WMIX + OFF_ODOUT) + (size_t)e * D * D, 0, r, scr, lane);
            }
            for (int i = blockIdx.x * (NWAVES * 64) + tid; i < 2 * 8 * 128 * 128; i += G * NWAVES * 64) {
                const int tt = (i >> 7) & 127, ss = i & 127;
                ((bf16_t*)(ws + WS_SMALLW))[i] = (bf16_t)((ss <= tt) ? f2bf(inp[6][i]) : 0u);
            }
            for (int i = blockIdx.x * (NWAVES * 64) + tid; i < 2 * 16 * 1024; i += G * NWAVES * 64) {
                const int o = i >> 14, j = (i >> 10) & 15, k = i & 1023;
                ((bf16_t*)(ws + WS_SMALLW + 512 * 1024))[i] = (bf16_t)f2bf(inp[11][((size_t)o * D + k) * OD_NSRC + 3072 + j] * inp[1][(size_t)(2 * o + 1) * D + k]);
            }
            for (int m = gw; m < M; m += NGW) {
                const f32x4* xr = (const f32x4*)(inp[0] + (size_t)m * D) + lane; f32x4 v[4]; float s = 0.f;
#pragma unroll
                for (int j = 0; j < 4; ++j) { v[j] = xr[64 * j]; s += dot4(v[j]); }
#pragma unroll
                for (int o = 1; o < 64; o <<= 1) s += __shfl_xor(s, o);
                u32x2* o8 = (u32x2*)(XB + (size_t)m * D) + lane;
#pragma unroll
                for (int j = 0; j < 4; ++j) { u32x2 w; w.x = pk2(v[j][0], v[j][1]); w.y = pk2(v[j][2], v[j][3]); o8[64 * j] = w; }
                if (lane < 16) RSQ[(size_t)m * 16 + lane] = (lane == 0) ? s : 0.f;
            }
        } else {
            const int L = (ph - 1) >> 3, sub = (ph - 1) & 7, e = L >> 1; const bool even = (L & 1) == 0;
            if (sub == 0) {
                pg8::StaticOrder S;
                if (even) {
                    pg8::Gemm g{XB, (const bf16_t*)(ws + WS_WMIX + OFF_EVIN) + (size_t)e * EV_N * D, M, EV_N, D, D}; S.init(M, EV_N, G, (int)blockIdx.x);
                    EpiEvenIn E{Z, RSQ, LNP, inp[8] + e * 64, inp[9] + e * 64};
                    pg8::gemm_phase<EpiEvenIn>(lds, g, S, E, tid);
                } else {
                    pg8::Gemm g{XB, (const bf16_t*)(ws + WS_WMIX + OFF_ODIN) + (size_t)e * OD_N * D, M, OD_N, D, D}; S.init(M, OD_N, G, (int)blockIdx.x);
                    EpiOddIn E{Z, RSQ};
                    pg8::gemm_phase<EpiOddIn>(lds, g, S, E, tid);
                    for (int grp = blockIdx.x; grp < M / 64; grp += G) ga_group(lds, XB, RSQ, (const bf16_t*)(ws + WS_SMALLW + 512 * 1024) + (size_t)e * 16 * D, (float*)(ws + WS_GA), grp, tid);
                }
            } else if (sub == 1) {
                if (even) {
                    bf16_t* P1 = (bf16_t*)(ws + WS_AUX); bf16_t* P2 = (bf16_t*)(ws + WS_AUX + 16 * MiB); float* L1 = (float*)(ws + WS_AUX + 32 * MiB); float* L2 = L1 + (size_t)M * 8;
                    for (int it = blockIdx.x; it < 3072; it += G) {
                        if (it < 1024) attn_item(lds, Z, 0, it, false, P1, L1, nullptr, nullptr, nullptr, nullptr, tid);
                        else if (it < 2048) attn_item(lds, Z, 2, it - 1024, false, P2, L2, nullptr, nullptr, nullptr, nullptr, tid);
                        else gmlp_item(lds, Z, LNP, inp[4] + e * 512, inp[5] + e * 512, (const bf16_t*)(ws + WS_SMALLW) + (size_t)e * 8 * 128 * 128, inp[7] + e * 8 * 128, it - 2048, tid);
                    }
                } else {
                    for (int it = blockIdx.x; it < 1024; it += G) gla_g1_item(lds, Z, (const float*)(ws + WS_GA), inp[12] + (size_t)e * 16 * 512, inp[13] + e * 512, (bf16_t*)(ws + WS_AUX), LNP, it, tid);
                }
            } else if (sub == 2 && even) {
                const bf16_t* P1 = (const bf16_t*)(ws + WS_AUX); const bf16_t* P2 = (const bf16_t*)(ws + WS_AUX + 16 * MiB); const float* L1 = (const float*)(ws + WS_AUX + 32 * MiB); const float* L2 = L1 + (size_t)M * 8;
                for (int it = blockIdx.x; it < 1024; it += G) attn_item(lds, Z, 4, it, true, nullptr, nullptr, P1, P2, L1, L2, tid);
            } else if (sub == 2) {
                gla_scan((bf16_t*)(ws + WS_AUX), LNP, tid, G);
            } else if (sub == 3) {
                for (int it = blockIdx.x; it < 1024; it += G) gla_g3_item(lds, Z, (const float*)(ws + WS_GA), inp[12] + (size_t)e * 16 * 512, inp[13] + e * 512, (const bf16_t*)(ws + WS_AUX), inp[14] + e * 256, it, tid);
            } else if (sub == 4 || sub == 7) {
                if (sub == 4) {
                    constexpr int I_GU = 16 * (GU_N / 32), I_DN = (FF / 64) * 32;
                    const float* wg = inp[16] + (size_t)L * D * FF; const float* wu = inp[17] + (size_t)L * D * FF; const float* wd = inp[20] + (size_t)L * FF * D;
                    for (int it = gw; it < I_GU + I_DN; it += NGW) {
                        if (it < I_GU) conv_item(wg, wu, FF, D, GU_N, inp[2] + (size_t)L * D, WGU, 2, it, scr, lane);
                        else conv_item(wd, nullptr, D, FF, D, nullptr, WDN, 0, it - I_GU, scr, lane);
                    }
                    __syncthreads();
                }
                pg8::StaticOrder S; S.init(M, D, G, (int)blockIdx.x);
                pg8::Gemm g;
                if (sub == 7) g = pg8::Gemm{Z, WDN, M, D, FF, FF};
                else if (even) g = pg8::Gemm{Z, (const bf16_t*)(ws + WS_WMIX + OFF_EVOUT) + (size_t)e * D * D, M, D, D, EV_N};
                else g = pg8::Gemm{Z + 1024, (const bf16_t*)(ws + WS_WMIX + OFF_ODOUT) + (size_t)e * D * D, M, D, D, OD_N};
                const float* xin = (L == 0 && sub == 4) ? inp[0] : X;
                EpiRes E{xin, X, XB, RSQ};
                pg8::gemm_phase<EpiRes>(lds, g, S, E, tid);
            } else if (sub == 5) {
                pg8::StaticOrder S; S.init(M, GU_N, G, (int)blockIdx.x);
                pg8::Gemm g{XB, WGU, M, GU_N, D, D};
                EpiF1 E{Z, RSQ, inp[18] + (size_t)L * 3 * FF, inp[19] + (size_t)L * FF, HALO, FIXP, FIXU, (LAS float*)(lds + LDSX_OFF)};
                pg8::gemm_phase<EpiF1>(lds, g, S, E, tid);
            } else if (sub == 6) {
                const float* cw = inp[18] + (size_t)L * 3 * FF;
                for (int idx = blockIdx.x * (NWAVES * 64) + tid; idx < 64 * 2 * FF; idx += G * NWAVES * 64) {
                    const int pm = idx / (2 * FF), rem = idx % (2 * FF), j = rem / FF, c = rem % FF;
                    if ((pm & 15) == 0) continue;
                    const float h1 = HALO[((size_t)(pm - 1) * 2 + 1) * FF + c], h0 = HALO[((size_t)(pm - 1) * 2 + 0) * FF + c];
                    float pre = FIXP[((size_t)pm * 2 + j) * FF + c];
                    if (j == 0) pre += cw[FF + c] * h1 + cw[c] * h0; else pre += cw[c] * h1;
                    Z[(size_t)(pm * 256 + j) * FF + c] = (bf16_t)f2bf(silu_f(pre) * FIXU[((size_t)pm * 2 + j) * FF + c]);
                }
            }
        }
    }
}

extern "C" void kernel_launch(void* const* d_in, const int* in_sizes, int n_in, void* d_out, int out_size, void* d_ws, size_t ws_size, hipStream_t stream) {
    static int grid = 0;
    if (grid == 0) {
        if (n_in != 21 || out_size != M * D || ws_size < WS_END) { fprintf(stderr, "kernel_launch: unexpected shapes (n_in %d out %d ws %zu)\n", n_in, out_size, ws_size); grid = -1; return; }
        int dev = 0, cus = 0, per_cu = 0;
        hipGetDevice(&dev); hipDeviceGetAttribute(&cus, hipDeviceAttributeMultiprocessorCount, dev);
        hipFuncSetAttribute((const void*)mega, hipFuncAttributeMaxDynamicSharedMemorySize, LDS_BYTES);
        hipOccupancyMaxActiveBlocksPerMultiprocessor(&per_cu, (const void*)mega, NWAVES * 64, LDS_BYTES);
        (void)hipGetLastError();
        if (per_cu < 1) per_cu = 1;
        if (per_cu > 1) per_cu = 1;
        grid = cus * per_cu;
        fprintf(stderr, "kernel_launch: grid %d (cus %d), ws %zu\n", grid, cus, ws_size);
    }
    if (grid < 0) return;
    hipMemsetAsync((char*)d_ws + WS_CTL, 0, CTL_ZERO_BYTES, stream);
    Args a{};
    for (int i = 0; i < 21; ++i) a.in[i] = (const float*)d_in[i];
    a.out = (float*)d_out; a.ws = (unsigned char*)d_ws;
    a.ph_lo = 0; a.ph_hi = NPHASE; a.li = 0;
    void* kargs[] = {&a};
    hipError_t le = hipLaunchCooperativeKernel((const void*)mega, dim3(grid), dim3(NWAVES * 64), kargs, LDS_BYTES, stream);
    if (le != hipSuccess) fprintf(stderr, "cooperative launch failed: %s\n", hipGetErrorString(le));
}
```

Measured before the change: 2.599 ms.

## Annotate global pointers, block-wide weight transpose, fold conv fixup into down-proj phase

All global pointers are tagged with address space 1 so the compiler can emit global loads and stores instead of flat ones. The per-wave 64x32 weight transpose becomes a block-wide 128x128 tile using vectorized loads and packed bf16 writes to LDS. The separate conv-halo fixup phase (sub 6) is removed and its work is done at the start of the down-projection phase for the row tiles each block will process. This removes one grid-wide phase and its barrier, but the fixup now runs serially before each block's GEMM work.

```diff
diff --git a/kernel.hip b/kernel.hip
--- a/kernel.hip
+++ b/kernel.hip
@@ -162,31 +162,31 @@
 }
 using pg8::Unit;
 
-__device__ __forceinline__ void row_rstd(const float* rsq, int rowb, int fq, float (&rs)[2][4]) {
+__device__ __forceinline__ void row_rstd(const GAS float* rsq, int rowb, int fq, float (&rs)[2][4]) {
 #pragma unroll
     for (int ai = 0; ai < 2; ++ai)
 #pragma unroll
         for (int m = 0; m < 4; ++m) {
             const int row = rowb + ai * 128 + m * 16;
-            const f32x4 p = *(const f32x4*)(rsq + (size_t)row * 16 + 4 * fq);
+            const f32x4 p = *(const GAS f32x4*)(rsq + (size_t)row * 16 + 4 * fq);
             float s = sum4(p); s += __shfl_xor(s, 16); s += __shfl_xor(s, 32);
             rs[ai][m] = rsqrtf(s * (1.0f / 1024.0f) + EPS);
         }
 }
 
 struct EpiEvenIn {
-    bf16_t* Z; const float* rsq; float* lnp; const float* qg; const float* kg;
+    GAS bf16_t* Z; const GAS float* rsq; GAS float* lnp; const GAS float* qg; const GAS float* kg;
     __device__ __forceinline__ void operator()(const f32x4 (&acc)[2][2][4][2], const Unit& u, int wr, int wc, int fr, int fq) const {
         asm volatile("" : "+v"(fr), "+v"(fq));
         const int rowb = u.pm * 256 + wr * 64 + fr, kind = u.pn >> 1;
         float rs[2][4]; row_rstd(rsq, rowb, fq, rs);
         if (kind == 1 || kind == 3) {
-            const float* g = (kind == 1) ? qg : kg; const float sc = (kind == 1) ? 0.125f : 1.0f;
+            const GAS float* g = (kind == 1) ? qg : kg; const float sc = (kind == 1) ? 0.125f : 1.0f;
             f32x4 gv[2][2];
 #pragma unroll
             for (int bj = 0; bj < 2; ++bj)
 #pragma unroll
-                for (int n = 0; n < 2; ++n) gv[bj][n] = *(const f32x4*)(g + 32 * bj + 8 * fq + 4 * n) * sc;
+                for (int n = 0; n < 2; ++n) gv[bj][n] = *(const GAS f32x4*)(g + 32 * bj + 8 * fq + 4 * n) * sc;
 #pragma unroll
             for (int ai = 0; ai < 2; ++ai)
 #pragma unroll
@@ -198,9 +198,9 @@
                         for (int n = 0; n < 2; ++n) ss += dot4(acc[ai][bj][m][n]);
                     ss += __shfl_xor(ss, 16); ss += __shfl_xor(ss, 32);
                     const float r = rs[ai][m], rh = rsqrtf(ss * r * r * (1.0f / 64.0f) + EPS) * r;
-                    bf16_t* rowp = Z + (size_t)(rowb + ai * 128 + m * 16) * EV_N + u.pn * 256 + 64 * wc + 8 * fq;
-#pragma unroll
-                    for (int bj = 0; bj < 2; ++bj) *(u32x4*)(rowp + 32 * bj) = pack8(acc[ai][bj][m][0] * rh * gv[bj][0], acc[ai][bj][m][1] * rh * gv[bj][1]);
+                    GAS bf16_t* rowp = Z + (size_t)(rowb + ai * 128 + m * 16) * EV_N + u.pn * 256 + 64 * wc + 8 * fq;
+#pragma unroll
+                    for (int bj = 0; bj < 2; ++bj) *(GAS u32x4*)(rowp + 32 * bj) = pack8(acc[ai][bj][m][0] * rh * gv[bj][0], acc[ai][bj][m][1] * rh * gv[bj][1]);
                 }
         } else {
 #pragma unroll
@@ -208,18 +208,18 @@
 #pragma unroll
                 for (int m = 0; m < 4; ++m) {
                     const float r = rs[ai][m]; const int row = rowb + ai * 128 + m * 16;
-                    bf16_t* rowp = Z + (size_t)row * EV_N + u.pn * 256 + 32 * wc + 8 * fq;
+                    GAS bf16_t* rowp = Z + (size_t)row * EV_N + u.pn * 256 + 32 * wc + 8 * fq;
                     float s1 = 0.f, s2 = 0.f;
 #pragma unroll
                     for (int bj = 0; bj < 2; ++bj) {
                         f32x4 v0 = acc[ai][bj][m][0] * r, v1 = acc[ai][bj][m][1] * r;
                         if (kind != 4) { v0 = gelu4(v0); v1 = gelu4(v1); }
                         if (kind == 2) { s1 += sum4(v0) + sum4(v1); s2 += dot4(v0) + dot4(v1); }
-                        *(u32x4*)(rowp + 128 * bj) = pack8(v0, v1);
+                        *(GAS u32x4*)(rowp + 128 * bj) = pack8(v0, v1);
                     }
                     if (kind == 2) {
                         s1 += __shfl_xor(s1, 16); s1 += __shfl_xor(s1, 32); s2 += __shfl_xor(s2, 16); s2 += __shfl_xor(s2, 32);
-                        if (fq == 0) *(f32x2*)(lnp + ((size_t)row * 8 + (u.pn & 1) * 4 + wc) * 2) = (f32x2){s1, s2};
+                        if (fq == 0) *(GAS f32x2*)(lnp + ((size_t)row * 8 + (u.pn & 1) * 4 + wc) * 2) = (f32x2){s1, s2};
                     }
                 }
         }
@@ -227,7 +227,7 @@
 };
 
 struct EpiOddIn {
-    bf16_t* Z; const float* rsq;
+    GAS bf16_t* Z; const GAS float* rsq;
     __device__ __forceinline__ void operator()(const f32x4 (&acc)[2][2][4][2], const Unit& u, int wr, int wc, int fr, int fq) const {
         asm volatile("" : "+v"(fr), "+v"(fq));
         const int rowb = u.pm * 256 + wr * 64 + fr;
@@ -238,7 +238,7 @@
 #pragma unroll
             for (int m = 0; m < 4; ++m) {
                 const float r = rs[ai][m] * sc;
-                bf16_t* rowp = Z + (size_t)(rowb + ai * 128 + m * 16) * OD_N + u.pn * 256 + 32 * wc + 8 * fq;
+                GAS bf16_t* rowp = Z + (size_t)(rowb + ai * 128 + m * 16) * OD_N + u.pn * 256 + 32 * wc + 8 * fq;
 #pragma unroll
                 for (int bj = 0; bj < 2; ++bj) {
                     f32x4 v0 = acc[ai][bj][m][0] * r, v1 = acc[ai][bj][m][1] * r;
@@ -246,14 +246,14 @@
 #pragma unroll
                         for (int e = 0; e < 4; ++e) { v0[e] = silu_f(v0[e]); v1[e] = silu_f(v1[e]); }
                     }
-                    *(u32x4*)(rowp + 128 * bj) = pack8(v0, v1);
+                    *(GAS u32x4*)(rowp + 128 * bj) = pack8(v0, v1);
                 }
             }
     }
 };
 
 struct EpiRes {
-    const float* xin; float* xout; bf16_t* xb; float* rsq;
+    const GAS float* xin; GAS float* xout; GAS bf16_t* xb; GAS float* rsq;
     __device__ __forceinline__ void operator()(const f32x4 (&acc)[2][2][4][2], const Unit& u, int wr, int wc, int fr, int fq) const {
         asm volatile("" : "+v"(fr), "+v"(fq));
         const int rowb = u.pm * 256 + wr * 64 + fr;
@@ -265,9 +265,9 @@
                 float ss = 0.f;
 #pragma unroll
                 for (int bj = 0; bj < 2; ++bj) {
-                    const f32x4 o0 = *(const f32x4*)(xin + off + 128 * bj) + acc[ai][bj][m][0], o1 = *(const f32x4*)(xin + off + 128 * bj + 4) + acc[ai][bj][m][1];
-                    *(f32x4*)(xout + off + 128 * bj) = o0; *(f32x4*)(xout + off + 128 * bj + 4) = o1;
-                    *(u32x4*)(xb + off + 128 * bj) = pack8(o0, o1);
+                    const f32x4 o0 = *(const GAS f32x4*)(xin + off + 128 * bj) + acc[ai][bj][m][0], o1 = *(const GAS f32x4*)(xin + off + 128 * bj + 4) + acc[ai][bj][m][1];
+                    *(GAS f32x4*)(xout + off + 128 * bj) = o0; *(GAS f32x4*)(xout + off + 128 * bj + 4) = o1;
+                    *(GAS u32x4*)(xb + off + 128 * bj) = pack8(o0, o1);
                     ss += dot4(o0) + dot4(o1);
                 }
                 ss += __shfl_xor(ss, 16); ss += __shfl_xor(ss, 32);
@@ -279,14 +279,14 @@
 #define DPP_MOV(old, src, ctrl, bc) __builtin_bit_cast(float, __builtin_amdgcn_update_dpp(__builtin_bit_cast(int, (float)(old)), __builtin_bit_cast(int, (float)(src)), (ctrl), 0xf, 0xf, (bc)))
 
 struct EpiF1 {
-    bf16_t* H; const float* rsq; const float* cw; const float* cb; float* halo; float* fixp; float* fixu; LAS float* ldsx;
+    GAS bf16_t* H; const GAS float* rsq; const GAS float* cw; const GAS float* cb; GAS float* halo; GAS float* fixp; GAS float* fixu; LAS float* ldsx;
     __device__ __forceinline__ void operator()(const f32x4 (&acc)[2][2][4][2], const Unit& u, int wr, int wc, int fr, int fq) const {
         asm volatile("" : "+v"(fr), "+v"(fq));
         const int rowb = u.pm * 256 + wr * 64 + fr, ch0 = u.pn * 128 + 32 * wc + 8 * fq, lc = 32 * wc + 8 * fq;
         float rs[2][4]; row_rstd(rsq, rowb, fq, rs);
         f32x4 w0[2], w1[2], w2[2], bb[2];
 #pragma unroll
-        for (int n = 0; n < 2; ++n) { w0[n] = *(const f32x4*)(cw + ch0 + 4 * n); w1[n] = *(const f32x4*)(cw + FF + ch0 + 4 * n); w2[n] = *(const f32x4*)(cw + 2 * FF + ch0 + 4 * n); bb[n] = *(const f32x4*)(cb + ch0 + 4 * n); }
+        for (int n = 0; n < 2; ++n) { w0[n] = *(const GAS f32x4*)(cw + ch0 + 4 * n); w1[n] = *(const GAS f32x4*)(cw + FF + ch0 + 4 * n); w2[n] = *(const GAS f32x4*)(cw + 2 * FF + ch0 + 4 * n); bb[n] = *(const GAS f32x4*)(cb + ch0 + 4 * n); }
         if (fr >= 14) {
 #pragma unroll
             for (int ai = 0; ai < 2; ++ai)
@@ -294,7 +294,7 @@
                 for (int n = 0; n < 2; ++n) {
                     const f32x4 gvl = acc[ai][0][3][n] * rs[ai][3];
                     *(LAS f32x4*)(ldsx + ((ai * 2 + wr) * 2 + (fr - 14)) * 128 + lc + 4 * n) = gvl;
-                    if (ai == 1 && wr == 1) *(f32x4*)(halo + ((size_t)u.pm * 2 + (fr - 14)) * FF + ch0 + 4 * n) = gvl;
+                    if (ai == 1 && wr == 1) *(GAS f32x4*)(halo + ((size_t)u.pm * 2 + (fr - 14)) * FF + ch0 + 4 * n) = gvl;
                 }
         }
         asm volatile("s_waitcnt lgkmcnt(0)" ::: "memory"); __builtin_amdgcn_s_barrier(); asm volatile("" ::: "memory");
@@ -326,10 +326,10 @@
                         pre[n][e] = pr; hv[n][e] = silu_f(pr) * upv[n][e];
                     }
                 }
-                *(u32x4*)(H + (size_t)row * FF + ch0) = pack8(hv[0], hv[1]);
+                *(GAS u32x4*)(H + (size_t)row * FF + ch0) = pack8(hv[0], hv[1]);
                 if (fix && blk == 0 && m == 0 && fr < 2) {
 #pragma unroll
-                    for (int n = 0; n < 2; ++n) { *(f32x4*)(fixp + ((size_t)u.pm * 2 + fr) * FF + ch0 + 4 * n) = pre[n]; *(f32x4*)(fixu + ((size_t)u.pm * 2 + fr) * FF + ch0 + 4 * n) = upv[n]; }
+                    for (int n = 0; n < 2; ++n) { *(GAS f32x4*)(fixp + ((size_t)u.pm * 2 + fr) * FF + ch0 + 4 * n) = pre[n]; *(GAS f32x4*)(fixu + ((size_t)u.pm * 2 + fr) * FF + ch0 + 4 * n) = upv[n]; }
                 }
                 pv[0] = cur[0]; pv[1] = cur[1];
             }
@@ -398,32 +398,49 @@
     __syncthreads();
 }
 
-__device__ __forceinline__ void transpose_item(const float* W, int ldw, int col0, const float* gk, bf16_t* WT, int K, int dstrow0, int k0, LAS float* scr, int lane) {
-#pragma unroll 8
-    for (int i = 0; i < 32; ++i) { const int kk = 2 * i + (lane >> 5); float v = W[(size_t)(k0 + kk) * ldw + col0 + (lane & 31)]; if (gk) v *= gk[k0 + kk]; scr[kk * 33 + (lane & 31)] = v; }
-    asm volatile("s_waitcnt lgkmcnt(0)" ::: "memory");
-    const int c = lane & 7;
-#pragma unroll
-    for (int j = 0; j < 4; ++j) { const int n = (lane >> 3) + 8 * j; const LAS float* s = scr + (8 * c) * 33 + n;
-        u32x4 o; o.x = pk2(s[0 * 33], s[1 * 33]); o.y = pk2(s[2 * 33], s[3 * 33]); o.z = pk2(s[4 * 33], s[5 * 33]); o.w = pk2(s[6 * 33], s[7 * 33]);
-        *(u32x4*)(WT + (size_t)(dstrow0 + n) * K + k0 + 8 * c) = o; }
-    asm volatile("s_waitcnt lgkmcnt(0)" ::: "memory");
-}
-__device__ __forceinline__ void conv_item(const float* W, const float* W2, int ldw, int K, int Ndst, const float* gk, bf16_t* WT, int map, int item, LAS float* scr, int lane) {
-    const int nblk = Ndst / 32, kb = item / nblk, nb = item % nblk, dstrow0 = 32 * nb;
-    const float* src = W; int col0 = dstrow0;
+__device__ __forceinline__ int conv_srccol(const int map, const int nd, bool& second) {
+    const int nb = nd >> 5, r = nd & 31; second = false;
     if (map == 1) {
         const int pn = nb >> 3, j = nb & 7, bj = j >> 2, wc = j & 3, kind = pn >> 1, zc = 256 * pn + 64 * wc + 32 * bj;
-        if (kind == 1) col0 = 1024 + (zc - 512);
-        else if (kind == 2) col0 = 512 + (dstrow0 - 1024);
-        else if (kind == 3) col0 = 1536 + (zc - 1536);
+        if (kind == 1) return 1024 + (zc - 512) + r;
+        if (kind == 2) return 512 + (nd - 1024);
+        if (kind == 3) return zc + r;
+        return nd;
     } else if (map == 2) {
-        const int pn = nb >> 3, j = nb & 7, bj = j >> 2;
-        col0 = 128 * pn + 32 * (j & 3); src = bj ? W2 : W;
-    }
-    transpose_item(src, ldw, col0, gk, WT, K, dstrow0, 64 * kb, scr, lane);
-}
-
+        const int pn = nb >> 3, j = nb & 7; second = (j >> 2) != 0;
+        return 128 * pn + 32 * (j & 3) + r;
+    }
+    return nd;
+}
+constexpr int CV_STR = 65;
+__device__ __forceinline__ void conv_block_item(LAS unsigned char* lds, const GAS float* W, const GAS float* W2, const int ldw, const int K, const int Ndst, const GAS float* gk, GAS bf16_t* WT, const int map, const int item, const int tid) {
+    const int nblk = Ndst >> 7, kb = item / nblk, nb = item % nblk, k0 = kb << 7, n0 = nb << 7;
+    const int l32 = tid & 31, rg = tid >> 5;
+    bool second; const int sc = conv_srccol(map, n0 + 4 * l32, second);
+    const GAS float* src = (second ? W2 : W) + (size_t)(k0 + 8 * rg) * ldw + sc;
+    f32x4 v[8];
+#pragma unroll
+    for (int i = 0; i < 8; ++i) v[i] = *(const GAS f32x4*)(src + (size_t)i * ldw);
+    if (gk) {
+        const f32x4 g0 = *(const GAS f32x4*)(gk + k0 + 8 * rg), g1 = *(const GAS f32x4*)(gk + k0 + 8 * rg + 4);
+#pragma unroll
+        for (int i = 0; i < 4; ++i) { v[i] = v[i] * g0[i]; v[4 + i] = v[4 + i] * g1[i]; }
+    }
+    LAS unsigned* T = (LAS unsigned*)lds;
+#pragma unroll
+    for (int i = 0; i < 4; ++i)
+#pragma unroll
+        for (int e = 0; e < 4; ++e) T[(4 * l32 + e) * CV_STR + 4 * rg + i] = cvt_pk_bf16(v[2 * i][e], v[2 * i + 1][e]);
+    __syncthreads();
+    const int c = tid & 15;
+#pragma unroll
+    for (int p = 0; p < 4; ++p) {
+        const int n = (tid >> 4) + 32 * p; const LAS unsigned* r = T + n * CV_STR + 4 * c;
+        u32x4 o; o.x = r[0]; o.y = r[1]; o.z = r[2]; o.w = r[3];
+        *(GAS u32x4*)(WT + (size_t)(n0 + n) * K + k0 + 8 * c) = o;
+    }
+    __syncthreads();
+}
 
 __device__ __forceinline__ void ph_gmlp_simple(LAS unsigned char* lds, bf16_t* Z, const float* LNP, const float* ln_g, const float* ln_b, const float* wsp, const float* bsp, int tid, int G) {
     LAS float* vn = (LAS float*)lds;
@@ -557,8 +574,8 @@
     return __builtin_shufflevector(lo, hi, 0, 1, 2, 3, 4, 5, 6, 7);
 }
 constexpr int AT_KSTR = 144, AT_VSTR = 160, AT_VOFF = 256 * AT_KSTR;
-__device__ __forceinline__ void attn_item(LAS unsigned char* lds, bf16_t* Z, const int dlog, const int idx, const bool final, bf16_t* Pout, float* Lout,
-                                          const bf16_t* P1, const bf16_t* P2, const float* L1, const float* L2, const int tid) {
+__device__ __forceinline__ void attn_item(LAS unsigned char* lds, GAS bf16_t* Z, const int dlog, const int idx, const bool final, GAS bf16_t* Pout, GAS float* Lout,
+                                          const GAS bf16_t* P1, const GAS bf16_t* P2, const GAS float* L1, const GAS float* L2, const int tid) {
     const int lane = tid & 63, w = __builtin_amdgcn_readfirstlane(tid >> 6), fr = lane & 15, g = lane >> 4;
     const int nbl = 5 - dlog, bh = idx >> 5, b = bh >> 3, h = bh & 7, rn = idx & 31, r = rn >> nbl, n = rn & ((1 << nbl) - 1);
     const size_t mb = (size_t)b * SEQ;
@@ -566,13 +583,13 @@
     for (int pass = 0; pass < 4; ++pass) {
         const int row = pass * 64 + (tid >> 3), ch = tid & 7, tok = (((128 * (n - 1) + row)) << dlog) + r;
         u32x4 kv = (u32x4){0u, 0u, 0u, 0u}, vv = (u32x4){0u, 0u, 0u, 0u};
-        if (tok >= 0) { const bf16_t* src = Z + (mb + tok) * EV_N + 64 * h + 8 * ch; kv = *(const u32x4*)(src + 1536); vv = *(const u32x4*)(src + 2048); }
+        if (tok >= 0) { const GAS bf16_t* src = Z + (mb + tok) * EV_N + 64 * h + 8 * ch; kv = *(const GAS u32x4*)(src + 1536); vv = *(const GAS u32x4*)(src + 2048); }
         *(LAS u32x4*)(lds + row * AT_KSTR + 16 * ch) = kv;
         *(LAS u32x4*)(lds + AT_VOFF + row * AT_VSTR + 16 * ch) = vv;
     }
     const int tq = ((128 * n + 16 * w + fr) << dlog) + r;
-    const bf16_t* qp = Z + (mb + tq) * EV_N + 512 + 64 * h;
-    const bf16x8 q0 = *(const bf16x8*)(qp + 8 * g), q1 = *(const bf16x8*)(qp + 32 + 8 * g);
+    const GAS bf16_t* qp = Z + (mb + tq) * EV_N + 512 + 64 * h;
+    const bf16x8 q0 = *(const GAS bf16x8*)(qp + 8 * g), q1 = *(const GAS bf16x8*)(qp + 32 + 8 * g);
     __syncthreads();
     f32x4 st[9];
 #pragma unroll
@@ -619,44 +636,44 @@
     }
     const float inv = 1.0f / l, lse = mx + __logf(l);
     if (!final) {
-        bf16_t* op = Pout + (mb + tq) * 512 + 64 * h + 4 * g;
-#pragma unroll
-        for (int dt = 0; dt < 4; ++dt) { u32x2 o; o.x = cvt_pk_bf16(ot[dt][0] * inv, ot[dt][1] * inv); o.y = cvt_pk_bf16(ot[dt][2] * inv, ot[dt][3] * inv); *(u32x2*)(op + 16 * dt) = o; }
+        GAS bf16_t* op = Pout + (mb + tq) * 512 + 64 * h + 4 * g;
+#pragma unroll
+        for (int dt = 0; dt < 4; ++dt) { u32x2 o; o.x = cvt_pk_bf16(ot[dt][0] * inv, ot[dt][1] * inv); o.y = cvt_pk_bf16(ot[dt][2] * inv, ot[dt][3] * inv); *(GAS u32x2*)(op + 16 * dt) = o; }
         if (g == 0) Lout[(mb + tq) * 8 + h] = lse;
     } else {
         const float l1 = L1[(mb + tq) * 8 + h], l2 = L2[(mb + tq) * 8 + h];
         const float mm = fmaxf(lse, fmaxf(l1, l2)), e0 = __expf(lse - mm), e1 = __expf(l1 - mm), e2 = __expf(l2 - mm), rs = 1.0f / (e0 + e1 + e2);
         const float w0 = e0 * rs * inv, w1 = e1 * rs, w2 = e2 * rs;
-        const bf16_t* p1 = P1 + (mb + tq) * 512 + 64 * h + 4 * g; const bf16_t* p2 = P2 + (mb + tq) * 512 + 64 * h + 4 * g;
-        bf16_t* op = Z + (mb + tq) * EV_N + 512 + 64 * h + 4 * g;
+        const GAS bf16_t* p1 = P1 + (mb + tq) * 512 + 64 * h + 4 * g; const GAS bf16_t* p2 = P2 + (mb + tq) * 512 + 64 * h + 4 * g;
+        GAS bf16_t* op = Z + (mb + tq) * EV_N + 512 + 64 * h + 4 * g;
 #pragma unroll
         for (int dt = 0; dt < 4; ++dt) {
-            const u32x2 a = *(const u32x2*)(p1 + 16 * dt), c = *(const u32x2*)(p2 + 16 * dt);
+            const u32x2 a = *(const GAS u32x2*)(p1 + 16 * dt), c = *(const GAS u32x2*)(p2 + 16 * dt);
             const float r0 = w0 * ot[dt][0] + w1 * bf2f((unsigned short)(a.x & 0xffffu)) + w2 * bf2f((unsigned short)(c.x & 0xffffu));
             const float r1 = w0 * ot[dt][1] + w1 * bf2f((unsigned short)(a.x >> 16)) + w2 * bf2f((unsigned short)(c.x >> 16));
             const float r2 = w0 * ot[dt][2] + w1 * bf2f((unsigned short)(a.y & 0xffffu)) + w2 * bf2f((unsigned short)(c.y & 0xffffu));
             const float r3 = w0 * ot[dt][3] + w1 * bf2f((unsigned short)(a.y >> 16)) + w2 * bf2f((unsigned short)(c.y >> 16));
-            u32x2 o; o.x = cvt_pk_bf16(r0, r1); o.y = cvt_pk_bf16(r2, r3); *(u32x2*)(op + 16 * dt) = o;
+            u32x2 o; o.x = cvt_pk_bf16(r0, r1); o.y = cvt_pk_bf16(r2, r3); *(GAS u32x2*)(op + 16 * dt) = o;
         }
     }
     __syncthreads();
 }
 constexpr int GM_STR = 160;
-__device__ __forceinline__ void gmlp_item(LAS unsigned char* lds, bf16_t* Z, const float* LNP, const float* ln_g, const float* ln_b, const bf16_t* Wbf, const float* bs, const int item, const int tid) {
+__device__ __forceinline__ void gmlp_item(LAS unsigned char* lds, GAS bf16_t* Z, const GAS float* LNP, const GAS float* ln_g, const GAS float* ln_b, const GAS bf16_t* Wbf, const GAS float* bs, const int item, const int tid) {
     const int lane = tid & 63, w = __builtin_amdgcn_readfirstlane(tid >> 6), fr = lane & 15, g4 = lane >> 4;
     const int chunk = item >> 3, g = item & 7, m0 = chunk * 128;
     {
         const int s = tid >> 2, c0 = (tid & 3) * 16; const size_t row = m0 + s;
         float s1 = 0.f, s2 = 0.f;
 #pragma unroll
-        for (int k = 0; k < 4; ++k) { const f32x4 p = *(const f32x4*)(LNP + row * 16 + 4 * k); s1 += p[0] + p[2]; s2 += p[1] + p[3]; }
+        for (int k = 0; k < 4; ++k) { const f32x4 p = *(const GAS f32x4*)(LNP + row * 16 + 4 * k); s1 += p[0] + p[2]; s2 += p[1] + p[3]; }
         const float mean = s1 * (1.f / 512.f), var = s2 * (1.f / 512.f) - mean * mean, rstd = rsqrtf(var + EPS);
-        const bf16_t* gp = Z + row * EV_N + 1024 + 64 * g + c0;
+        const GAS bf16_t* gp = Z + row * EV_N + 1024 + 64 * g + c0;
 #pragma unroll
         for (int hh = 0; hh < 2; ++hh) {
-            const u32x4 raw = *(const u32x4*)(gp + 8 * hh);
-            const f32x4 la = *(const f32x4*)(ln_g + 64 * g + c0 + 8 * hh), lb = *(const f32x4*)(ln_g + 64 * g + c0 + 8 * hh + 4);
-            const f32x4 ba = *(const f32x4*)(ln_b + 64 * g + c0 + 8 * hh), bb = *(const f32x4*)(ln_b + 64 * g + c0 + 8 * hh + 4);
+            const u32x4 raw = *(const GAS u32x4*)(gp + 8 * hh);
+            const f32x4 la = *(const GAS f32x4*)(ln_g + 64 * g + c0 + 8 * hh), lb = *(const GAS f32x4*)(ln_g + 64 * g + c0 + 8 * hh + 4);
+            const f32x4 ba = *(const GAS f32x4*)(ln_b + 64 * g + c0 + 8 * hh), bb = *(const GAS f32x4*)(ln_b + 64 * g + c0 + 8 * hh + 4);
             f32x4 x0, x1;
             x0[0] = bf2f((unsigned short)(raw.x & 0xffffu)); x0[1] = bf2f((unsigned short)(raw.x >> 16)); x0[2] = bf2f((unsigned short)(raw.y & 0xffffu)); x0[3] = bf2f((unsigned short)(raw.y >> 16));
             x1[0] = bf2f((unsigned short)(raw.z & 0xffffu)); x1[1] = bf2f((unsigned short)(raw.z >> 16)); x1[2] = bf2f((unsigned short)(raw.w & 0xffffu)); x1[3] = bf2f((unsigned short)(raw.w >> 16));
@@ -669,24 +686,24 @@
 #pragma unroll
     for (int ct = 0; ct < 4; ++ct) acc[ct] = (f32x4){0.f, 0.f, 0.f, 0.f};
     const int t = 16 * w + fr, qq = fr >> 2, pp = fr & 3;
-    const bf16_t* wrow = Wbf + ((size_t)g * 128 + t) * 128 + 8 * g4;
+    const GAS bf16_t* wrow = Wbf + ((size_t)g * 128 + t) * 128 + 8 * g4;
 #pragma unroll
     for (int ks = 0; ks < 4; ++ks) {
         if (32 * ks <= 16 * w + 15) {
-            const bf16x8 bfr = *(const bf16x8*)(wrow + 32 * ks);
+            const bf16x8 bfr = *(const GAS bf16x8*)(wrow + 32 * ks);
             const LAS unsigned char* a0 = lds + (32 * ks + 8 * g4 + qq) * GM_STR + 8 * pp;
 #pragma unroll
             for (int ct = 0; ct < 4; ++ct) acc[ct] = __builtin_amdgcn_mfma_f32_16x16x32_bf16(tr_pair(a0 + 32 * ct, a0 + 4 * GM_STR + 32 * ct), bfr, acc[ct], 0, 0, 0);
         }
     }
     const float bias = bs[g * 128 + t];
-    bf16_t* up = Z + (size_t)(m0 + t) * EV_N + 64 * g + 4 * g4;
+    GAS bf16_t* up = Z + (size_t)(m0 + t) * EV_N + 64 * g + 4 * g4;
 #pragma unroll
     for (int ct = 0; ct < 4; ++ct) {
-        const u32x2 a = *(const u32x2*)(up + 16 * ct);
+        const u32x2 a = *(const GAS u32x2*)(up + 16 * ct);
         u32x2 o; o.x = cvt_pk_bf16(bf2f((unsigned short)(a.x & 0xffffu)) * (acc[ct][0] + bias), bf2f((unsigned short)(a.x >> 16)) * (acc[ct][1] + bias));
         o.y = cvt_pk_bf16(bf2f((unsigned short)(a.y & 0xffffu)) * (acc[ct][2] + bias), bf2f((unsigned short)(a.y >> 16)) * (acc[ct][3] + bias));
-        *(u32x2*)(up + 16 * ct) = o;
+        *(GAS u32x2*)(up + 16 * ct) = o;
     }
     __syncthreads();
 }
@@ -695,10 +712,10 @@
 constexpr int GL_GAL = 0, GL_SEG = 4096, GL_A = 8192;
 constexpr int G1_KSSTR = 144, G1_V = GL_A + 128 * G1_KSSTR, GL_VSTR = 544;
 constexpr int G3_QSTR = 272, G3_KT = GL_A + 64 * G3_QSTR, G3_V = G3_KT + 64 * G3_QSTR, G3_SSQ = G3_V + 64 * GL_VSTR;
-__device__ __forceinline__ void gla_decay(LAS unsigned char* lds, const float* GA, const float* w_a2, const float* b_a, const int h, const size_t m0, const int tid, float (&bl)[2][8], float (&tot)[2]) {
+__device__ __forceinline__ void gla_decay(LAS unsigned char* lds, const GAS float* GA, const GAS float* w_a2, const GAS float* b_a, const int h, const size_t m0, const int tid, float (&bl)[2][8], float (&tot)[2]) {
     LAS float* gal = (LAS float*)(lds + GL_GAL); LAS float* seg = (LAS float*)(lds + GL_SEG);
     const int kp = tid & 63, s8 = tid >> 6;
-    if (tid < 256) *(LAS f32x4*)(gal + 4 * tid) = *(const f32x4*)(GA + m0 * 16 + 4 * tid);
+    if (tid < 256) *(LAS f32x4*)(gal + 4 * tid) = *(const GAS f32x4*)(GA + m0 * 16 + 4 * tid);
     float wa[2][16], ba[2];
 #pragma unroll
     for (int c = 0; c < 2; ++c) {
@@ -728,12 +745,12 @@
 #pragma unroll
     for (int i = 0; i < 8; ++i) { bl[0][i] += pre[0]; bl[1][i] += pre[1]; }
 }
-__device__ __forceinline__ void gla_stage_v(LAS unsigned char* vl, const bf16_t* Z, const int h, const size_t m0, const int tid) {
+__device__ __forceinline__ void gla_stage_v(LAS unsigned char* vl, const GAS bf16_t* Z, const int h, const size_t m0, const int tid) {
 #pragma unroll
     for (int p = 0; p < 4; ++p) { const int idx = p * 512 + tid, t = idx >> 5, ch = idx & 31;
-        *(LAS u32x4*)(vl + t * GL_VSTR + 16 * ch) = *(const u32x4*)(Z + (m0 + t) * OD_N + 1024 + 256 * h + 8 * ch); }
-}
-__device__ __forceinline__ void gla_g1_item(LAS unsigned char* lds, const bf16_t* Z, const float* GA, const float* w_a2, const float* b_a, bf16_t* KVT, float* DEC, const int item, const int tid) {
+        *(LAS u32x4*)(vl + t * GL_VSTR + 16 * ch) = *(const GAS u32x4*)(Z + (m0 + t) * OD_N + 1024 + 256 * h + 8 * ch); }
+}
+__device__ __forceinline__ void gla_g1_item(LAS unsigned char* lds, const GAS bf16_t* Z, const GAS float* GA, const GAS float* w_a2, const GAS float* b_a, GAS bf16_t* KVT, GAS float* DEC, const int item, const int tid) {
     const int lane = tid & 63, w = __builtin_amdgcn_readfirstlane(tid >> 6), fr = lane & 15, g = lane >> 4;
     const int bh = item >> 6, n = item & 63, h = bh & 3; const size_t m0 = (size_t)(bh >> 2) * SEQ + 64 * n;
     float bl[2][8], tot[2];
@@ -743,13 +760,13 @@
         float ks[2][8];
 #pragma unroll
         for (int i = 0; i < 8; ++i) {
-            const unsigned kk = *(const unsigned*)(Z + (m0 + 8 * s8 + i) * OD_N + 512 + 128 * h + 2 * kp);
+            const unsigned kk = *(const GAS unsigned*)(Z + (m0 + 8 * s8 + i) * OD_N + 512 + 128 * h + 2 * kp);
             ks[0][i] = bf2f((unsigned short)(kk & 0xffffu)) * __expf(tot[0] - bl[0][i]); ks[1][i] = bf2f((unsigned short)(kk >> 16)) * __expf(tot[1] - bl[1][i]);
         }
 #pragma unroll
         for (int c = 0; c < 2; ++c)
             *(LAS u32x4*)(lds + GL_A + (2 * kp + c) * G1_KSSTR + 16 * s8) = pack8((f32x4){ks[c][0], ks[c][1], ks[c][2], ks[c][3]}, (f32x4){ks[c][4], ks[c][5], ks[c][6], ks[c][7]});
-        if (s8 == 0) *(f32x2*)(DEC + (size_t)item * 128 + 2 * kp) = (f32x2){__expf(tot[0]), __expf(tot[1])};
+        if (s8 == 0) *(GAS f32x2*)(DEC + (size_t)item * 128 + 2 * kp) = (f32x2){__expf(tot[0]), __expf(tot[1])};
     }
     gla_stage_v(lds + G1_V, Z, h, m0, tid);
     __syncthreads();
@@ -757,37 +774,37 @@
     const bf16x8 a0 = *(const LAS bf16x8*)ar, a1 = *(const LAS bf16x8*)(ar + 64);
     const int qq = fr >> 2, pp = fr & 3;
     const LAS unsigned char* vb = lds + G1_V + (8 * g + qq) * GL_VSTR + 8 * pp;
-    bf16_t* outp = KVT + (size_t)item * 32768 + (size_t)fr * 128 + 16 * w + 4 * g;
+    GAS bf16_t* outp = KVT + (size_t)item * 32768 + (size_t)fr * 128 + 16 * w + 4 * g;
 #pragma unroll
     for (int vt = 0; vt < 16; ++vt) {
         f32x4 c = (f32x4){0.f, 0.f, 0.f, 0.f};
         c = __builtin_amdgcn_mfma_f32_16x16x32_bf16(a0, tr_pair(vb + 32 * vt, vb + 4 * GL_VSTR + 32 * vt), c, 0, 0, 0);
         c = __builtin_amdgcn_mfma_f32_16x16x32_bf16(a1, tr_pair(vb + 32 * GL_VSTR + 32 * vt, vb + 36 * GL_VSTR + 32 * vt), c, 0, 0, 0);
         u32x2 o; o.x = cvt_pk_bf16(c[0], c[1]); o.y = cvt_pk_bf16(c[2], c[3]);
-        *(u32x2*)(outp + (size_t)vt * 16 * 128) = o;
-    }
-    __syncthreads();
-}
-__device__ __forceinline__ void gla_scan(bf16_t* KVT, const float* DEC, const int tid, const int G) {
+        *(GAS u32x2*)(outp + (size_t)vt * 16 * 128) = o;
+    }
+    __syncthreads();
+}
+__device__ __forceinline__ void gla_scan(GAS bf16_t* KVT, const GAS float* DEC, const int tid, const int G) {
     for (int gid = blockIdx.x * (NWAVES * 64) + tid; gid < 16 * 8192; gid += G * NWAVES * 64) {
         const int bh = gid >> 13, off = (gid & 8191) * 4, k4 = gid & 31;
-        bf16_t* p = KVT + (size_t)bh * 64 * 32768 + off; const float* dp = DEC + (size_t)bh * 64 * 128 + 4 * k4;
+        GAS bf16_t* p = KVT + (size_t)bh * 64 * 32768 + off; const GAS float* dp = DEC + (size_t)bh * 64 * 128 + 4 * k4;
         f32x4 S = (f32x4){0.f, 0.f, 0.f, 0.f};
         for (int n0 = 0; n0 < 64; n0 += 8) {
             u32x2 kv[8]; f32x4 dc[8];
 #pragma unroll
-            for (int i = 0; i < 8; ++i) { kv[i] = *(const u32x2*)(p + (size_t)(n0 + i) * 32768); dc[i] = *(const f32x4*)(dp + (n0 + i) * 128); }
+            for (int i = 0; i < 8; ++i) { kv[i] = *(const GAS u32x2*)(p + (size_t)(n0 + i) * 32768); dc[i] = *(const GAS f32x4*)(dp + (n0 + i) * 128); }
 #pragma unroll
             for (int i = 0; i < 8; ++i) {
                 u32x2 o; o.x = cvt_pk_bf16(S[0], S[1]); o.y = cvt_pk_bf16(S[2], S[3]);
-                *(u32x2*)(p + (size_t)(n0 + i) * 32768) = o;
+                *(GAS u32x2*)(p + (size_t)(n0 + i) * 32768) = o;
                 S[0] = dc[i][0] * S[0] + bf2f((unsigned short)(kv[i].x & 0xffffu)); S[1] = dc[i][1] * S[1] + bf2f((unsigned short)(kv[i].x >> 16));
                 S[2] = dc[i][2] * S[2] + bf2f((unsigned short)(kv[i].y & 0xffffu)); S[3] = dc[i][3] * S[3] + bf2f((unsigned short)(kv[i].y >> 16));
             }
         }
     }
 }
-__device__ __forceinline__ void gla_g3_item(LAS unsigned char* lds, bf16_t* Z, const float* GA, const float* w_a2, const float* b_a, const bf16_t* KVT, const float* head_g, const int item, const int tid) {
+__device__ __forceinline__ void gla_g3_item(LAS unsigned char* lds, GAS bf16_t* Z, const GAS float* GA, const GAS float* w_a2, const GAS float* b_a, const GAS bf16_t* KVT, const GAS float* head_g, const int item, const int tid) {
     const int lane = tid & 63, w = __builtin_amdgcn_readfirstlane(tid >> 6), fr = lane & 15, g = lane >> 4;
     const int bh = item >> 6, n = item & 63, h = bh & 3; const size_t m0 = (size_t)(bh >> 2) * SEQ + 64 * n;
     float bl[2][8], tot[2];
@@ -796,7 +813,7 @@
 #pragma unroll
     for (int i = 0; i < 8; ++i) {
         const int t = 8 * s8 + i;
-        const unsigned qv = *(const unsigned*)(Z + (m0 + t) * OD_N + 128 * h + 2 * kp), kv = *(const unsigned*)(Z + (m0 + t) * OD_N + 512 + 128 * h + 2 * kp);
+        const unsigned qv = *(const GAS unsigned*)(Z + (m0 + t) * OD_N + 128 * h + 2 * kp), kv = *(const GAS unsigned*)(Z + (m0 + t) * OD_N + 512 + 128 * h + 2 * kp);
         const float e0 = __expf(bl[0][i]), e1 = __expf(bl[1][i]), f0 = __expf(-bl[0][i]), f1 = __expf(-bl[1][i]);
         *(LAS unsigned*)(lds + GL_A + t * G3_QSTR + 4 * kp) = cvt_pk_bf16(bf2f((unsigned short)(qv & 0xffffu)) * e0, bf2f((unsigned short)(qv >> 16)) * e1);
         *(LAS unsigned*)(lds + G3_KT + t * G3_QSTR + 4 * kp) = cvt_pk_bf16(bf2f((unsigned short)(kv & 0xffffu)) * f0, bf2f((unsigned short)(kv >> 16)) * f1);
@@ -832,9 +849,9 @@
     for (int vi = 0; vi < 2; ++vi) {
         const int vt = 2 * w + vi;
         bf16x8 sf[4];
-        const bf16_t* sp = KVT + (size_t)item * 32768 + (size_t)(16 * vt + fr) * 128 + 8 * g;
-#pragma unroll
-        for (int ks = 0; ks < 4; ++ks) sf[ks] = *(const bf16x8*)(sp + 32 * ks);
+        const GAS bf16_t* sp = KVT + (size_t)item * 32768 + (size_t)(16 * vt + fr) * 128 + 8 * g;
+#pragma unroll
+        for (int ks = 0; ks < 4; ++ks) sf[ks] = *(const GAS bf16x8*)(sp + 32 * ks);
         const LAS unsigned char* vb = lds + G3_V + (4 * g + qq) * GL_VSTR + 32 * vt + 8 * pp;
         const bf16x8 va = tr_pair(vb, vb + 16 * GL_VSTR), vc = tr_pair(vb + 32 * GL_VSTR, vb + 48 * GL_VSTR);
 #pragma unroll
@@ -860,23 +877,23 @@
 #pragma unroll
         for (int vi = 0; vi < 2; ++vi) {
             const int vc0 = 32 * w + 16 * vi + 4 * g;
-            const f32x4 hg = *(const f32x4*)(head_g + vc0);
-            bf16_t* row = Z + (m0 + 16 * tt + fr) * OD_N + 256 * h + vc0;
-            const u32x2 sr = *(const u32x2*)(row + 2048);
+            const f32x4 hg = *(const GAS f32x4*)(head_g + vc0);
+            GAS bf16_t* row = Z + (m0 + 16 * tt + fr) * OD_N + 256 * h + vc0;
+            const u32x2 sr = *(const GAS u32x2*)(row + 2048);
             const f32x4 c = acc[vi][tt];
             u32x2 o; o.x = cvt_pk_bf16(c[0] * rstd * hg[0] * bf2f((unsigned short)(sr.x & 0xffffu)), c[1] * rstd * hg[1] * bf2f((unsigned short)(sr.x >> 16)));
             o.y = cvt_pk_bf16(c[2] * rstd * hg[2] * bf2f((unsigned short)(sr.y & 0xffffu)), c[3] * rstd * hg[3] * bf2f((unsigned short)(sr.y >> 16)));
-            *(u32x2*)(row + 1024) = o;
-        }
-    }
-    __syncthreads();
-}
-__device__ __forceinline__ void ga_group(LAS unsigned char* lds, const bf16_t* XB, const float* RSQ, const bf16_t* WGA, float* GA, const int grp, const int tid) {
+            *(GAS u32x2*)(row + 1024) = o;
+        }
+    }
+    __syncthreads();
+}
+__device__ __forceinline__ void ga_group(LAS unsigned char* lds, const GAS bf16_t* XB, const GAS float* RSQ, const GAS bf16_t* WGA, GAS float* GA, const int grp, const int tid) {
     const int lane = tid & 63, w = __builtin_amdgcn_readfirstlane(tid >> 6), fr = lane & 15, g = lane >> 4, tt = w & 3, kh = w >> 2;
-    const bf16_t* ap = XB + (size_t)(64 * grp + 16 * tt + fr) * D + 512 * kh + 8 * g; const bf16_t* bp = WGA + (size_t)fr * D + 512 * kh + 8 * g;
+    const GAS bf16_t* ap = XB + (size_t)(64 * grp + 16 * tt + fr) * D + 512 * kh + 8 * g; const GAS bf16_t* bp = WGA + (size_t)fr * D + 512 * kh + 8 * g;
     f32x4 c = (f32x4){0.f, 0.f, 0.f, 0.f};
 #pragma unroll 4
-    for (int ks = 0; ks < 16; ++ks) c = __builtin_amdgcn_mfma_f32_16x16x32_bf16(*(const bf16x8*)(ap + 32 * ks), *(const bf16x8*)(bp + 32 * ks), c, 0, 0, 0);
+    for (int ks = 0; ks < 16; ++ks) c = __builtin_amdgcn_mfma_f32_16x16x32_bf16(*(const GAS bf16x8*)(ap + 32 * ks), *(const GAS bf16x8*)(bp + 32 * ks), c, 0, 0, 0);
     LAS float* pl = (LAS float*)lds;
 #pragma unroll
     for (int e = 0; e < 4; ++e) pl[(kh * 64 + 16 * tt + 4 * g + e) * 16 + fr] = c[e];
@@ -885,7 +902,7 @@
         const int t = i >> 4; const size_t row = (size_t)64 * grp + t;
         float s = 0.f;
 #pragma unroll
-        for (int q = 0; q < 4; ++q) s += sum4(*(const f32x4*)(RSQ + row * 16 + 4 * q));
+        for (int q = 0; q < 4; ++q) s += sum4(*(const GAS f32x4*)(RSQ + row * 16 + 4 * q));
         GA[row * 16 + (i & 15)] = (pl[i] + pl[1024 + i]) * rsqrtf(s * (1.0f / 1024.0f) + EPS);
     }
     __syncthreads();
@@ -895,6 +912,7 @@
 constexpr int NPHASE = 1 + 8 * DEPTH;
 struct Args { const float* in[21]; float* out; unsigned char* ws; int ph_lo, ph_hi, li, pad; };
 
+#define GIN(i) ((const GAS float*)inp[i])
 __global__ void __launch_bounds__(NWAVES * 64, 2) mega(Args args) {
     extern __shared__ __attribute__((aligned(16))) unsigned char lds_raw[];
     LAS unsigned char* lds = (LAS unsigned char*)lds_raw;
@@ -910,7 +928,7 @@
 
     bool first = true;
     for (int ph = args.ph_lo; ph < args.ph_hi; ++ph) {
-        if (ph > 0) { const int L_ = (ph - 1) >> 3, sub_ = (ph - 1) & 7; if ((L_ & 1) == 0 && sub_ == 3) continue; }
+        if (ph > 0) { const int L_ = (ph - 1) >> 3, sub_ = (ph - 1) & 7; if (sub_ == 6 || ((L_ & 1) == 0 && sub_ == 3)) continue; }
         if (!first) xcd_barrier(bar);
         first = false;
         const __attribute__((address_space(4))) cfp_t* inp = inp0; asm volatile("" : "+s"(inp));
@@ -919,31 +937,31 @@
         const int lane = tid & 63, wave = __builtin_amdgcn_readfirstlane(tid >> 6);
         const int gw = blockIdx.x * NWAVES + wave, NGW = G * NWAVES;
         LAS float* scr = (LAS float*)(lds + wave * 16384);
-        float* X = args.out; asm volatile("" : "+s"(X));
-        bf16_t* XB = (bf16_t*)(ws + WS_XB); bf16_t* Z = (bf16_t*)(ws + WS_Z);
-        float* RSQ = (float*)(ws + WS_RSQ); float* LNP = (float*)(ws + WS_LNP);
-        float* HALO = (float*)(ws + WS_HALO); float* FIXP = (float*)(ws + WS_FIXP); float* FIXU = (float*)(ws + WS_FIXU);
-        bf16_t* WGU = (bf16_t*)(ws + WS_WFFN); bf16_t* WDN = (bf16_t*)(ws + WS_WFFN + OFF_WDOWN);
+        GAS float* X = (GAS float*)args.out; asm volatile("" : "+s"(X));
+        GAS bf16_t* XB = (GAS bf16_t*)(ws + WS_XB); GAS bf16_t* Z = (GAS bf16_t*)(ws + WS_Z);
+        GAS float* RSQ = (GAS float*)(ws + WS_RSQ); GAS float* LNP = (GAS float*)(ws + WS_LNP);
+        GAS float* HALO = (GAS float*)(ws + WS_HALO); GAS float* FIXP = (GAS float*)(ws + WS_FIXP); GAS float* FIXU = (GAS float*)(ws + WS_FIXU);
+        GAS bf16_t* WGU = (GAS bf16_t*)(ws + WS_WFFN); GAS bf16_t* WDN = (GAS bf16_t*)(ws + WS_WFFN + OFF_WDOWN);
         if (ph == 0) {
-            constexpr int I_EVIN = 16 * (EV_N / 32), I_SQ = 16 * 32, I_ODIN = 16 * (OD_N / 32);
+            constexpr int I_EVIN = 8 * (EV_N / 128), I_SQ = 8 * 8, I_ODIN = 8 * (OD_N / 128);
             constexpr int PER = I_EVIN + I_SQ + I_ODIN + I_SQ;
-            for (int it = gw; it < 2 * PER; it += NGW) {
+            for (int it = blockIdx.x; it < 2 * PER; it += G) {
                 const int e = it / PER; int r = it % PER;
-                if (r < I_EVIN) { conv_item(inp[3] + (size_t)e * D * EV_N, nullptr, EV_N, D, EV_N, inp[1] + (size_t)(2 * e) * D, (bf16_t*)(ws + WS_WMIX + OFF_EVIN) + (size_t)e * EV_N * D, 1, r, scr, lane); continue; } r -= I_EVIN;
-                if (r < I_SQ) { conv_item(inp[10] + (size_t)e * D * D, nullptr, D, D, D, nullptr, (bf16_t*)(ws + WS_WMIX + OFF_EVOUT) + (size_t)e * D * D, 0, r, scr, lane); continue; } r -= I_SQ;
-                if (r < I_ODIN) { conv_item(inp[11] + (size_t)e * D * OD_NSRC, nullptr, OD_NSRC, D, OD_N, inp[1] + (size_t)(2 * e + 1) * D, (bf16_t*)(ws + WS_WMIX + OFF_ODIN) + (size_t)e * OD_N * D, 0, r, scr, lane); continue; } r -= I_ODIN;
-                conv_item(inp[15] + (size_t)e * D * D, nullptr, D, D, D, nullptr, (bf16_t*)(ws + WS_WMIX + OFF_ODOUT) + (size_t)e * D * D, 0, r, scr, lane);
+                if (r < I_EVIN) { conv_block_item(lds, GIN(3) + (size_t)e * D * EV_N, nullptr, EV_N, D, EV_N, GIN(1) + (size_t)(2 * e) * D, (GAS bf16_t*)(ws + WS_WMIX + OFF_EVIN) + (size_t)e * EV_N * D, 1, r, tid); continue; } r -= I_EVIN;
+                if (r < I_SQ) { conv_block_item(lds, GIN(10) + (size_t)e * D * D, nullptr, D, D, D, nullptr, (GAS bf16_t*)(ws + WS_WMIX + OFF_EVOUT) + (size_t)e * D * D, 0, r, tid); continue; } r -= I_SQ;
+                if (r < I_ODIN) { conv_block_item(lds, GIN(11) + (size_t)e * D * OD_NSRC, nullptr, OD_NSRC, D, OD_N, GIN(1) + (size_t)(2 * e + 1) * D, (GAS bf16_t*)(ws + WS_WMIX + OFF_ODIN) + (size_t)e * OD_N * D, 0, r, tid); continue; } r -= I_ODIN;
+                conv_block_item(lds, GIN(15) + (size_t)e * D * D, nullptr, D, D, D, nullptr, (GAS bf16_t*)(ws + WS_WMIX + OFF_ODOUT) + (size_t)e * D * D, 0, r, tid);
             }
             for (int i = blockIdx.x * (NWAVES * 64) + tid; i < 2 * 8 * 128 * 128; i += G * NWAVES * 64) {
                 const int tt = (i >> 7) & 127, ss = i & 127;
-                ((bf16_t*)(ws + WS_SMALLW))[i] = (bf16_t)((ss <= tt) ? f2bf(inp[6][i]) : 0u);
+                ((GAS bf16_t*)(ws + WS_SMALLW))[i] = (bf16_t)((ss <= tt) ? f2bf(GIN(6)[i]) : 0u);
             }
             for (int i = blockIdx.x * (NWAVES * 64) + tid; i < 2 * 16 * 1024; i += G * NWAVES * 64) {
                 const int o = i >> 14, j = (i >> 10) & 15, k = i & 1023;
-                ((bf16_t*)(ws + WS_SMALLW + 512 * 1024))[i] = (bf16_t)f2bf(inp[11][((size_t)o * D + k) * OD_NSRC + 3072 + j] * inp[1][(size_t)(2 * o + 1) * D + k]);
+                ((GAS bf16_t*)(ws + WS_SMALLW + 512 * 1024))[i] = (bf16_t)f2bf(GIN(11)[((size_t)o * D + k) * OD_NSRC + 3072 + j] * GIN(1)[(size_t)(2 * o + 1) * D + k]);
             }
             for (int m = gw; m < M; m += NGW) {
-                const f32x4* xr = (const f32x4*)(inp[0] + (size_t)m * D) + lane; f32x4 v[4]; float s = 0.f;
+                const f32x4* xr = (const f32x4*)(GIN(0) + (size_t)m * D) + lane; f32x4 v[4]; float s = 0.f;
 #pragma unroll
                 for (int j = 0; j < 4; ++j) { v[j] = xr[64 * j]; s += dot4(v[j]); }
 #pragma unroll
@@ -958,66 +976,70 @@
             if (sub == 0) {
                 pg8::StaticOrder S;
                 if (even) {
-                    pg8::Gemm g{XB, (const bf16_t*)(ws + WS_WMIX + OFF_EVIN) + (size_t)e * EV_N * D, M, EV_N, D, D}; S.init(M, EV_N, G, (int)blockIdx.x);
-                    EpiEvenIn E{Z, RSQ, LNP, inp[8] + e * 64, inp[9] + e * 64};
+                    pg8::Gemm g{(const bf16_t*)XB, (const bf16_t*)(ws + WS_WMIX + OFF_EVIN) + (size_t)e * EV_N * D, M, EV_N, D, D}; S.init(M, EV_N, G, (int)blockIdx.x);
+                    EpiEvenIn E{Z, RSQ, LNP, GIN(8) + e * 64, GIN(9) + e * 64};
                     pg8::gemm_phase<EpiEvenIn>(lds, g, S, E, tid);
                 } else {
-                    pg8::Gemm g{XB, (const bf16_t*)(ws + WS_WMIX + OFF_ODIN) + (size_t)e * OD_N * D, M, OD_N, D, D}; S.init(M, OD_N, G, (int)blockIdx.x);
+                    pg8::Gemm g{(const bf16_t*)XB, (const bf16_t*)(ws + WS_WMIX + OFF_ODIN) + (size_t)e * OD_N * D, M, OD_N, D, D}; S.init(M, OD_N, G, (int)blockIdx.x);
                     EpiOddIn E{Z, RSQ};
                     pg8::gemm_phase<EpiOddIn>(lds, g, S, E, tid);
-                    for (int grp = blockIdx.x; grp < M / 64; grp += G) ga_group(lds, XB, RSQ, (const bf16_t*)(ws + WS_SMALLW + 512 * 1024) + (size_t)e * 16 * D, (float*)(ws + WS_GA), grp, tid);
+                    for (int grp = blockIdx.x; grp < M / 64; grp += G) ga_group(lds, XB, RSQ, (const GAS bf16_t*)(ws + WS_SMALLW + 512 * 1024) + (size_t)e * 16 * D, (GAS float*)(ws + WS_GA), grp, tid);
                 }
             } else if (sub == 1) {
                 if (even) {
-                    bf16_t* P1 = (bf16_t*)(ws + WS_AUX); bf16_t* P2 = (bf16_t*)(ws + WS_AUX + 16 * MiB); float* L1 = (float*)(ws + WS_AUX + 32 * MiB); float* L2 = L1 + (size_t)M * 8;
+                    GAS bf16_t* P1 = (GAS bf16_t*)(ws + WS_AUX); GAS bf16_t* P2 = (GAS bf16_t*)(ws + WS_AUX + 16 * MiB); GAS float* L1 = (GAS float*)(ws + WS_AUX + 32 * MiB); GAS float* L2 = L1 + (size_t)M * 8;
                     for (int it = blockIdx.x; it < 3072; it += G) {
                         if (it < 1024) attn_item(lds, Z, 0, it, false, P1, L1, nullptr, nullptr, nullptr, nullptr, tid);
                         else if (it < 2048) attn_item(lds, Z, 2, it - 1024, false, P2, L2, nullptr, nullptr, nullptr, nullptr, tid);
-                        else gmlp_item(lds, Z, LNP, inp[4] + e * 512, inp[5] + e * 512, (const bf16_t*)(ws + WS_SMALLW) + (size_t)e * 8 * 128 * 128, inp[7] + e * 8 * 128, it - 2048, tid);
+                        else gmlp_item(lds, Z, LNP, GIN(4) + e * 512, GIN(5) + e * 512, (const GAS bf16_t*)(ws + WS_SMALLW) + (size_t)e * 8 * 128 * 128, GIN(7) + e * 8 * 128, it - 2048, tid);
                     }
                 } else {
-                    for (int it = blockIdx.x; it < 1024; it += G) gla_g1_item(lds, Z, (const float*)(ws + WS_GA), inp[12] + (size_t)e * 16 * 512, inp[13] + e * 512, (bf16_t*)(ws + WS_AUX), LNP, it, tid);
+                    for (int it = blockIdx.x; it < 1024; it += G) gla_g1_item(lds, Z, (const GAS float*)(ws + WS_GA), GIN(12) + (size_t)e * 16 * 512, GIN(13) + e * 512, (GAS bf16_t*)(ws + WS_AUX), LNP, it, tid);
                 }
             } else if (sub == 2 && even) {
-                const bf16_t* P1 = (const bf16_t*)(ws + WS_AUX); const bf16_t* P2 = (const bf16_t*)(ws + WS_AUX + 16 * MiB); const float* L1 = (const float*)(ws + WS_AUX + 32 * MiB); const float* L2 = L1 + (size_t)M * 8;
+                const GAS bf16_t* P1 = (const GAS bf16_t*)(ws + WS_AUX); const GAS bf16_t* P2 = (const GAS bf16_t*)(ws + WS_AUX + 16 * MiB); const GAS float* L1 = (const GAS float*)(ws + WS_AUX + 32 * MiB); const GAS float* L2 = L1 + (size_t)M * 8;
                 for (int it = blockIdx.x; it < 1024; it += G) attn_item(lds, Z, 4, it, true, nullptr, nullptr, P1, P2, L1, L2, tid);
             } else if (sub == 2) {
-                gla_scan((bf16_t*)(ws + WS_AUX), LNP, tid, G);
+                gla_scan((GAS bf16_t*)(ws + WS_AUX), LNP, tid, G);
             } else if (sub == 3) {
-                for (int it = blockIdx.x; it < 1024; it += G) gla_g3_item(lds, Z, (const float*)(ws + WS_GA), inp[12] + (size_t)e * 16 * 512, inp[13] + e * 512, (const bf16_t*)(ws + WS_AUX), inp[14] + e * 256, it, tid);
+                for (int it = blockIdx.x; it < 1024; it += G) gla_g3_item(lds, Z, (const GAS float*)(ws + WS_GA), GIN(12) + (size_t)e * 16 * 512, GIN(13) + e * 512, (const GAS bf16_t*)(ws + WS_AUX), GIN(14) + e * 256, it, tid);
             } else if (sub == 4 || sub == 7) {
                 if (sub == 4) {
-                    constexpr int I_GU = 16 * (GU_N / 32), I_DN = (FF / 64) * 32;
-                    const float* wg = inp[16] + (size_t)L * D * FF; const float* wu = inp[17] + (size_t)L * D * FF; const float* wd = inp[20] + (size_t)L * FF * D;
-                    for (int it = gw; it < I_GU + I_DN; it += NGW) {
-                        if (it < I_GU) conv_item(wg, wu, FF, D, GU_N, inp[2] + (size_t)L * D, WGU, 2, it, scr, lane);
-                        else conv_item(wd, nullptr, D, FF, D, nullptr, WDN, 0, it - I_GU, scr, lane);
+                    constexpr int I_GU = 8 * (GU_N / 128), I_DN = (FF / 128) * 8;
+                    const GAS float* wg = GIN(16) + (size_t)L * D * FF; const GAS float* wu = GIN(17) + (size_t)L * D * FF; const GAS float* wd = GIN(20) + (size_t)L * FF * D;
+                    for (int it = blockIdx.x; it < I_GU + I_DN; it += G) {
+                        if (it < I_GU) conv_block_item(lds, wg, wu, FF, D, GU_N, GIN(2) + (size_t)L * D, WGU, 2, it, tid);
+                        else conv_block_item(lds, wd, nullptr, D, FF, D, nullptr, WDN, 0, it - I_GU, tid);
                     }
                     __syncthreads();
                 }
                 pg8::StaticOrder S; S.init(M, D, G, (int)blockIdx.x);
+                if (sub == 7) {
+                    const GAS float* cw = GIN(18) + (size_t)L * 3 * FF; Unit fu;
+                    for (int i = 0; S.next(i, fu); ++i) {
+                        const int pm = fu.pm; if ((pm & 15) == 0) continue;
+                        for (int idx = tid; idx < 2 * FF; idx += NWAVES * 64) {
+                            const int j = idx / FF, c = idx % FF;
+                            const float h1 = HALO[((size_t)(pm - 1) * 2 + 1) * FF + c], h0 = HALO[((size_t)(pm - 1) * 2 + 0) * FF + c];
+                            float pre = FIXP[((size_t)pm * 2 + j) * FF + c];
+                            if (j == 0) pre += cw[FF + c] * h1 + cw[c] * h0; else pre += cw[c] * h1;
+                            Z[(size_t)(pm * 256 + j) * FF + c] = (bf16_t)f2bf(silu_f(pre) * FIXU[((size_t)pm * 2 + j) * FF + c]);
+                        }
+                    }
+                    asm volatile("s_waitcnt vmcnt(0)" ::: "memory"); __syncthreads();
+                }
                 pg8::Gemm g;
-                if (sub == 7) g = pg8::Gemm{Z, WDN, M, D, FF, FF};
-                else if (even) g = pg8::Gemm{Z, (const bf16_t*)(ws + WS_WMIX + OFF_EVOUT) + (size_t)e * D * D, M, D, D, EV_N};
-                else g = pg8::Gemm{Z + 1024, (const bf16_t*)(ws + WS_WMIX + OFF_ODOUT) + (size_t)e * D * D, M, D, D, OD_N};
-                const float* xin = (L == 0 && sub == 4) ? inp[0] : X;
+                if (sub == 7) g = pg8::Gemm{(const bf16_t*)Z, (const bf16_t*)WDN, M, D, FF, FF};
+                else if (even) g = pg8::Gemm{(const bf16_t*)Z, (const bf16_t*)(ws + WS_WMIX + OFF_EVOUT) + (size_t)e * D * D, M, D, D, EV_N};
+                else g = pg8::Gemm{(const bf16_t*)(Z + 1024), (const bf16_t*)(ws + WS_WMIX + OFF_ODOUT) + (size_t)e * D * D, M, D, D, OD_N};
+                const GAS float* xin = (L == 0 && sub == 4) ? GIN(0) : (const GAS float*)X;
                 EpiRes E{xin, X, XB, RSQ};
                 pg8::gemm_phase<EpiRes>(lds, g, S, E, tid);
             } else if (sub == 5) {
                 pg8::StaticOrder S; S.init(M, GU_N, G, (int)blockIdx.x);
-                pg8::Gemm g{XB, WGU, M, GU_N, D, D};
-                EpiF1 E{Z, RSQ, inp[18] + (size_t)L * 3 * FF, inp[19] + (size_t)L * FF, HALO, FIXP, FIXU, (LAS float*)(lds + LDSX_OFF)};
+                pg8::Gemm g{(const bf16_t*)XB, (const bf16_t*)WGU, M, GU_N, D, D};
+                EpiF1 E{Z, RSQ, GIN(18) + (size_t)L * 3 * FF, GIN(19) + (size_t)L * FF, HALO, FIXP, FIXU, (LAS float*)(lds + LDSX_OFF)};
                 pg8::gemm_phase<EpiF1>(lds, g, S, E, tid);
-            } else if (sub == 6) {
-                const float* cw = inp[18] + (size_t)L * 3 * FF;
-                for (int idx = blockIdx.x * (NWAVES * 64) + tid; idx < 64 * 2 * FF; idx += G * NWAVES * 64) {
-                    const int pm = idx / (2 * FF), rem = idx % (2 * FF), j = rem / FF, c = rem % FF;
-                    if ((pm & 15) == 0) continue;
-                    const float h1 = HALO[((size_t)(pm - 1) * 2 + 1) * FF + c], h0 = HALO[((size_t)(pm - 1) * 2 + 0) * FF + c];
-                    float pre = FIXP[((size_t)pm * 2 + j) * FF + c];
-                    if (j == 0) pre += cw[FF + c] * h1 + cw[c] * h0; else pre += cw[c] * h1;
-                    Z[(size_t)(pm * 256 + j) * FF + c] = (bf16_t)f2bf(silu_f(pre) * FIXU[((size_t)pm * 2 + j) * FF + c]);
-                }
             }
         }
     }
```

Result: faster. 2.419 ms (-6.9%).
